# Kernel optimization log

Hardware: AMD Instinct MI355X
Metric: run time of the kernel (lower is better)

The kernel has to match this reference:

```python
"""Hybrid YOCO-style decoder trunk: multi-head latent attention (MLA) layers first, then
MoBA block-sparse attention layers that all read ONE shared key/value set computed from the
residual stream after the last MLA layer. Each layer is a single gated mixer sub-layer
(Mamba-style SiLU gate path from the same input projection), with DeepNorm post-LayerNorm:
    x <- LayerNorm(alpha * x + mixer(x)),  alpha = (2*DEPTH)^(1/4).

Inputs:  x (BATCH, SEQ, D_MODEL) float32 plus the learned parameters built in setup_inputs().
Output:  (BATCH, SEQ, D_MODEL).
"""
import jax, jax.numpy as jnp
from jax import lax

D_MODEL = 1024
BATCH = 16
SEQ = 2048
DEPTH = 2

N_A = DEPTH // 2
N_B = DEPTH - N_A

H_A = 16
NOPE_A = 64
ROPE_A = 32
V_A = 64
Q_LORA = 768
KV_LORA = 256
WIDTH_A = H_A * V_A
QBLOCK = 128

H_B = 16
HD_B = 64
WIDTH_B = H_B * HD_B
MOBA_BLOCK = 256
MOBA_TOPK = 3
QCHUNK = 8

THETA = 10000.0
LN_EPS = 1e-5
RMS_EPS = 1e-6
ALPHA = (2 * DEPTH) ** 0.25
BETA = (8 * DEPTH) ** (-0.25)


def rope_tables(seq, dim):
    inv = THETA ** (-jnp.arange(0, dim, 2, dtype=jnp.float32) / dim)
    ang = jnp.arange(seq, dtype=jnp.float32)[:, None] * inv[None, :]
    ang = jnp.concatenate([ang, ang], axis=-1)
    return jnp.cos(ang), jnp.sin(ang)


def apply_rope(x, cos, sin):
    x1, x2 = jnp.split(x, 2, axis=-1)
    rot = jnp.concatenate([-x2, x1], axis=-1)
    return (x * cos + rot * sin).astype(x.dtype)


def layer_norm(x, g, b):
    xf = x.astype(jnp.float32)
    mu = jnp.mean(xf, axis=-1, keepdims=True)
    var = jnp.mean(jnp.square(xf - mu), axis=-1, keepdims=True)
    return ((xf - mu) * lax.rsqrt(var + LN_EPS) * g + b).astype(x.dtype)


def rms_norm(x, g):
    xf = x.astype(jnp.float32)
    return (xf * lax.rsqrt(jnp.mean(jnp.square(xf), axis=-1, keepdims=True) + RMS_EPS) * g).astype(x.dtype)


def mla_mixer(x, w_in, q_norm, kv_norm, w_uq, w_ukv, w_o, cos, sin):
    """Gated multi-head latent attention, causal. x: (B,S,D) -> (B,S,D)."""
    B, S, _ = x.shape
    h = x @ w_in
    c_q, c_kv, k_rope, gate = jnp.split(h, [Q_LORA, Q_LORA + KV_LORA, Q_LORA + KV_LORA + ROPE_A], axis=-1)
    q = (rms_norm(c_q, q_norm) @ w_uq).reshape(B, S, H_A, NOPE_A + ROPE_A)
    q_nope = q[..., :NOPE_A]
    q_rope = apply_rope(q[..., NOPE_A:], cos[None, :, None, :], sin[None, :, None, :])
    kv = (rms_norm(c_kv, kv_norm) @ w_ukv).reshape(B, S, H_A, NOPE_A + V_A)
    k_nope, v = kv[..., :NOPE_A], kv[..., NOPE_A:]
    k_rope = apply_rope(k_rope, cos[None], sin[None])
    scale = (NOPE_A + ROPE_A) ** -0.5
    outs = []
    for i in range(S // QBLOCK):
        q0, kend = i * QBLOCK, (i + 1) * QBLOCK
        s = (jnp.einsum('bqhd,bkhd->bhqk', q_nope[:, q0:kend], k_nope[:, :kend])
             + jnp.einsum('bqhr,bkr->bhqk', q_rope[:, q0:kend], k_rope[:, :kend])).astype(jnp.float32) * scale
        q_pos = q0 + jnp.arange(QBLOCK)
        mask = jnp.arange(kend)[None, :] <= q_pos[:, None]
        p = jax.nn.softmax(jnp.where(mask, s, -jnp.inf), axis=-1).astype(v.dtype)
        outs.append(jnp.einsum('bhqk,bkhd->bqhd', p, v[:, :kend]))
    o = jnp.concatenate(outs, axis=1).reshape(B, S, WIDTH_A)
    return (o * jax.nn.silu(gate)) @ w_o


def moba_shared_kv(x, w_kv, cos, sin):
    """Shared key/value side of every MoBA layer, from the stream after the last MLA layer.
    Returns key blocks, value blocks (B,H,NB,BLOCK,HD) and block-mean keys (B,H,NB,HD)."""
    B, S, _ = x.shape
    kv = x @ w_kv
    k = kv[..., :WIDTH_B].reshape(B, S, H_B, HD_B)
    v = kv[..., WIDTH_B:].reshape(B, S, H_B, HD_B)
    k = apply_rope(k, cos[None, :, None, :], sin[None, :, None, :])
    nb = -(-S // MOBA_BLOCK)
    pad = nb * MOBA_BLOCK - S
    k = jnp.pad(k, ((0, 0), (0, pad), (0, 0), (0, 0)))
    v = jnp.pad(v, ((0, 0), (0, pad), (0, 0), (0, 0)))
    k_blocks = k.reshape(B, nb, MOBA_BLOCK, H_B, HD_B).transpose(0, 3, 1, 2, 4)
    v_blocks = v.reshape(B, nb, MOBA_BLOCK, H_B, HD_B).transpose(0, 3, 1, 2, 4)
    cnt = jnp.clip(S - jnp.arange(nb) * MOBA_BLOCK, 1, MOBA_BLOCK).astype(jnp.float32)
    k_mean = (jnp.sum(k_blocks.astype(jnp.float32), axis=3) / cnt[:, None]).astype(k.dtype)
    return k_blocks, v_blocks, k_mean


def moba_mixer(x, k_blocks, v_blocks, k_mean, w_in, w_o, cos, sin):
    """Gated MoBA attention over the shared K/V. x: (B,S,D) -> (B,S,D)."""
    B, S, _ = x.shape
    nb = k_blocks.shape[2]
    h = x @ w_in
    q, gate = h[..., :WIDTH_B], h[..., WIDTH_B:]
    q = apply_rope(q.reshape(B, S, H_B, HD_B), cos[None, :, None, :], sin[None, :, None, :])
    q = q.transpose(0, 2, 1, 3)
    gs = jnp.einsum('bhsd,bhnd->bhsn', q, k_mean).astype(jnp.float32)
    q_blk = jnp.arange(S) // MOBA_BLOCK
    past = jnp.arange(nb)[None, :] < q_blk[:, None]
    gs = jnp.where(past, gs, -jnp.inf)
    topk = min(MOBA_TOPK, nb)
    _, idx = lax.top_k(gs, topk)
    valid = idx < q_blk[:, None]
    n_chunks = S // QCHUNK
    q_c = q.reshape(B, H_B, n_chunks, QCHUNK, HD_B).transpose(2, 0, 1, 3, 4)
    idx_c = idx.reshape(B, H_B, n_chunks, QCHUNK, topk).transpose(2, 0, 1, 3, 4)
    valid_c = valid.reshape(B, H_B, n_chunks, QCHUNK, topk).transpose(2, 0, 1, 3, 4)
    starts = jnp.arange(n_chunks, dtype=jnp.int32) * QCHUNK
    b_ix = jnp.arange(B)[:, None, None, None]
    h_ix = jnp.arange(H_B)[None, :, None, None]
    scale = HD_B ** -0.5

    def attend(args):
        qq, ii, vv, start = args
        k_sel = k_blocks[b_ix, h_ix, ii]
        v_sel = v_blocks[b_ix, h_ix, ii]
        qb = start // MOBA_BLOCK
        k_own = lax.dynamic_index_in_dim(k_blocks, qb, axis=2, keepdims=False)
        v_own = lax.dynamic_index_in_dim(v_blocks, qb, axis=2, keepdims=False)
        s_sel = jnp.einsum('bhcd,bhctkd->bhctk', qq, k_sel).astype(jnp.float32) * scale
        s_sel = jnp.where(vv[..., None], s_sel, -jnp.inf).reshape(B, H_B, QCHUNK, topk * MOBA_BLOCK)
        s_own = jnp.einsum('bhcd,bhkd->bhck', qq, k_own).astype(jnp.float32) * scale
        k_pos = qb * MOBA_BLOCK + jnp.arange(MOBA_BLOCK)
        q_pos = start + jnp.arange(QCHUNK)
        s_own = jnp.where(k_pos[None, :] <= q_pos[:, None], s_own, -jnp.inf)
        p = jax.nn.softmax(jnp.concatenate([s_sel, s_own], axis=-1), axis=-1).astype(qq.dtype)
        p_sel = p[..., :topk * MOBA_BLOCK].reshape(B, H_B, QCHUNK, topk, MOBA_BLOCK)
        p_own = p[..., topk * MOBA_BLOCK:]
        return (jnp.einsum('bhctk,bhctkd->bhcd', p_sel, v_sel)
                + jnp.einsum('bhck,bhkd->bhcd', p_own, v_own))

    o = lax.map(attend, (q_c, idx_c, valid_c, starts))
    o = o.transpose(1, 0, 3, 2, 4).reshape(B, S, WIDTH_B)
    return (o * jax.nn.silu(gate)) @ w_o


def setup_inputs(seed: int = 0) -> dict:
    key = jax.random.key(seed)
    ks = jax.random.split(key, 14)

    def nrm(k, shape, fan_in, scale=1.0):
        return jax.random.normal(k, shape, jnp.float32) * (scale * fan_in ** -0.5)

    x = jax.random.normal(ks[0], (BATCH, SEQ, D_MODEL), jnp.float32)
    mla_w_in = nrm(ks[1], (N_A, D_MODEL, Q_LORA + KV_LORA + ROPE_A + WIDTH_A), D_MODEL)
    mla_q_norm = 1.0 + 0.02 * jax.random.normal(ks[2], (N_A, Q_LORA), jnp.float32)
    mla_kv_norm = 1.0 + 0.02 * jax.random.normal(ks[3], (N_A, KV_LORA), jnp.float32)
    mla_w_uq = nrm(ks[4], (N_A, Q_LORA, H_A * (NOPE_A + ROPE_A)), Q_LORA)
    mla_w_ukv = nrm(ks[5], (N_A, KV_LORA, H_A * (NOPE_A + V_A)), KV_LORA)
    mla_w_o = nrm(ks[6], (N_A, WIDTH_A, D_MODEL), WIDTH_A, BETA)
    moba_w_kv = nrm(ks[7], (D_MODEL, 2 * WIDTH_B), D_MODEL)
    moba_w_in = nrm(ks[8], (N_B, D_MODEL, 2 * WIDTH_B), D_MODEL)
    moba_w_o = nrm(ks[9], (N_B, WIDTH_B, D_MODEL), WIDTH_B, BETA)
    ln_g = 1.0 + 0.02 * jax.random.normal(ks[10], (DEPTH, D_MODEL), jnp.float32)
    ln_b = 0.02 * jax.random.normal(ks[11], (DEPTH, D_MODEL), jnp.float32)
    return {"x": x, "mla_w_in": mla_w_in, "mla_q_norm": mla_q_norm, "mla_kv_norm": mla_kv_norm,
            "mla_w_uq": mla_w_uq, "mla_w_ukv": mla_w_ukv, "mla_w_o": mla_w_o,
            "moba_w_kv": moba_w_kv, "moba_w_in": moba_w_in, "moba_w_o": moba_w_o,
            "ln_g": ln_g, "ln_b": ln_b}


def reference(x, mla_w_in, mla_q_norm, mla_kv_norm, mla_w_uq, mla_w_ukv, mla_w_o,
              moba_w_kv, moba_w_in, moba_w_o, ln_g, ln_b):
    S = x.shape[1]
    cos_a, sin_a = rope_tables(S, ROPE_A)
    cos_b, sin_b = rope_tables(S, HD_B)
    shared = None
    for layer in range(DEPTH):
        if layer < N_A:
            y = mla_mixer(x, mla_w_in[layer], mla_q_norm[layer], mla_kv_norm[layer],
                          mla_w_uq[layer], mla_w_ukv[layer], mla_w_o[layer], cos_a, sin_a)
        else:
            if shared is None:
                shared = moba_shared_kv(x, moba_w_kv, cos_b, sin_b)
            j = layer - N_A
            y = moba_mixer(x, shared[0], shared[1], shared[2], moba_w_in[j], moba_w_o[j], cos_b, sin_b)
        x = layer_norm(ALPHA * x + y, ln_g[layer], ln_b[layer])
    return x
```

## Files before the change

kernel.hip:

```cpp
#include <hip/hip_runtime.h>
#include <hip/hip_cooperative_groups.h>
#include <cstdio>
#include <cstdint>
namespace cg = cooperative_groups;
namespace pg8 {
#define PG8_LAS __attribute__((address_space(3)))
typedef unsigned short bf16_t;
typedef short bf16x8 __attribute__((ext_vector_type(8)));
typedef float f32x4 __attribute__((ext_vector_type(4)));
typedef unsigned u32x4 __attribute__((ext_vector_type(4)));
constexpr int BM = 256, BK = 64, HALF = 128, HTB = HALF * BK * 2  , STAGE_BYTES = 8 * HTB, NXCD = 8, WGM = 8;

__host__ __device__ __forceinline__ int lds_byte(int r, int c) { const int st = (r >> 4) * 2 + (c >> 5), rr = r & 15, cc = c & 31, ob = rr * 64 + cc * 2; return st * 1024 + (ob ^ (((ob >> 9) & 1) << 5)); }
__host__ __device__ __forceinline__ void stage_rc(int b, int& R, int& C) { const int st = b / 1024, sb = b % 1024, swz = sb ^ (((sb >> 9) & 1) << 5); R = (st >> 1) * 16 + swz / 64; C = (st & 1) * 32 + (swz % 64) / 2; }
__host__ __device__ __forceinline__ int perm32(int rho) { const int n = rho >> 4, i = rho & 15; return 8 * (i >> 2) + 4 * n + (i & 3); }

struct Unit { int pm, pn; };
struct Gemm { const bf16_t* A; const bf16_t* Bt; int M, N, K; };

struct StaticOrder {
    int nM, nN, nwg, G, c;
    __host__ __device__ void init(int M, int N, int G_, int c_) { nM = M / BM; nN = N / BM; nwg = nM * nN; G = G_; c = c_; }
    __host__ __device__ bool next(int i, Unit& u) const {
        const long L = (long)i * G + c; if (L >= nwg) return false;
        int wgid = (int)L; { const int q = nwg / NXCD, r = nwg % NXCD, xcd = wgid % NXCD, off = wgid / NXCD; wgid = (xcd < r ? xcd * (q + 1) : r * (q + 1) + (xcd - r) * q) + off; }
        const int nig = WGM * nN, gid = wgid / nig, fm = gid * WGM, gsz = (nM - fm) < WGM ? (nM - fm) : WGM;
        u.pm = fm + ((wgid % nig) % gsz); u.pn = (wgid % nig) / gsz; return true;
    }
    __device__ __forceinline__ void a_ready(const Unit&) const {}
    __device__ __forceinline__ void done(const Unit&) const {}
};

__device__ __forceinline__ unsigned cvt_pk_bf16(float lo, float hi) { unsigned r; asm volatile("v_cvt_pk_bf16_f32 %0, %1, %2" : "=v"(r) : "v"(lo), "v"(hi)); return r; }
typedef unsigned u32x2 __attribute__((ext_vector_type(2)));
__device__ __forceinline__ void st_bf16x4(bf16_t* p, f32x4 v) { u32x2 w; w.x = cvt_pk_bf16(v[0], v[1]); w.y = cvt_pk_bf16(v[2], v[3]); *(u32x2*)p = w; }
__device__ __forceinline__ float silu_f(float v) { return v * __builtin_amdgcn_rcpf(1.0f + __builtin_amdgcn_exp2f(-1.4426950408889634f * v)); }
__device__ __forceinline__ f32x4 silu4(f32x4 v) { return (f32x4){silu_f(v[0]), silu_f(v[1]), silu_f(v[2]), silu_f(v[3])}; }


struct Epi1 {
    static constexpr bool PERM = false, AFTER_DRAIN = false;
    bf16_t* cq; bf16_t* ckv; bf16_t* gate; bf16_t* krope; float* ssq; const float* cosA; const float* sinA;
    __device__ __forceinline__ void operator()(const f32x4 (&acc)[2][2][4][2], const Unit& u, int wr, int wc, int fr, int fq) const {
        const int pn = u.pn;
#pragma unroll
        for (int ai = 0; ai < 2; ++ai)
#pragma unroll
            for (int m = 0; m < 4; ++m) {
                const int row = u.pm * BM + ai * HALF + wr * 64 + m * 16 + fr;
                if (pn < 4) {
                    float s = 0.f;
                    bf16_t* dst = (pn < 3) ? cq + (size_t)row * 768 + pn * 256 : ckv + (size_t)row * 256;
#pragma unroll
                    for (int bj = 0; bj < 2; ++bj)
#pragma unroll
                        for (int n = 0; n < 2; ++n) { const f32x4 v = acc[ai][bj][m][n]; s += (v[0] * v[0] + v[1] * v[1]) + (v[2] * v[2] + v[3] * v[3]);
                            st_bf16x4(dst + bj * HALF + wc * 32 + n * 16 + 4 * fq, v); }
                    s += __shfl_xor(s, 16); s += __shfl_xor(s, 32);
                    if (fq == 0) ssq[(size_t)row * 16 + pn * 4 + wc] = s;
                } else if (pn < 8) {
                    bf16_t* dst = gate + (size_t)row * 1024 + (pn - 4) * 256;
#pragma unroll
                    for (int bj = 0; bj < 2; ++bj)
#pragma unroll
                        for (int n = 0; n < 2; ++n) st_bf16x4(dst + bj * HALF + wc * 32 + n * 16 + 4 * fq, silu4(acc[ai][bj][m][n]));
                } else if (wc == 0) {
                    const int pos = row & 2047;
                    const f32x4 c = *(const f32x4*)(cosA + pos * 16 + 4 * fq), sn = *(const f32x4*)(sinA + pos * 16 + 4 * fq);
                    const f32x4 v0 = acc[ai][0][m][0], v1 = acc[ai][0][m][1];
                    st_bf16x4(krope + (size_t)row * 32 + 4 * fq, v0 * c - v1 * sn);
                    st_bf16x4(krope + (size_t)row * 32 + 16 + 4 * fq, v1 * c + v0 * sn);
                }
            }
    }
};
struct Epi2 {
    static constexpr bool PERM = false, AFTER_DRAIN = false;
    bf16_t* Q; const float* ssq; const float* cosA; const float* sinA; float qs;
    __device__ __forceinline__ void operator()(const f32x4 (&acc)[2][2][4][2], const Unit& u, int wr, int wc, int fr, int fq) const {
#pragma unroll
        for (int ai = 0; ai < 2; ++ai)
#pragma unroll
            for (int m = 0; m < 4; ++m) {
                const int row = u.pm * BM + ai * HALF + wr * 64 + m * 16 + fr;
                const f32x4* sp = (const f32x4*)(ssq + (size_t)row * 16);
                const f32x4 s0 = sp[0], s1 = sp[1], s2 = sp[2];
                const float t = ((s0[0] + s0[1]) + (s0[2] + s0[3])) + ((s1[0] + s1[1]) + (s1[2] + s1[3])) + ((s2[0] + s2[1]) + (s2[2] + s2[3]));
                const float sc = qs / sqrtf(t * (1.0f / 768.0f) + 1e-6f);
                const int pos = row & 2047;
                bf16_t* dst = Q + (size_t)row * 1536 + u.pn * 256 + wc * 32 + 4 * fq;
#pragma unroll
                for (int bj = 0; bj < 2; ++bj) {
                    const int g = u.pn * 8 + bj * 4 + wc;
                    const f32x4 v0 = acc[ai][bj][m][0] * sc, v1 = acc[ai][bj][m][1] * sc;
                    if (g % 3 == 2) {
                        const f32x4 c = *(const f32x4*)(cosA + pos * 16 + 4 * fq), sn = *(const f32x4*)(sinA + pos * 16 + 4 * fq);
                        st_bf16x4(dst + bj * HALF, v0 * c - v1 * sn); st_bf16x4(dst + bj * HALF + 16, v1 * c + v0 * sn);
                    } else { st_bf16x4(dst + bj * HALF, v0); st_bf16x4(dst + bj * HALF + 16, v1); }
                }
            }
    }
};
struct Epi3 {
    static constexpr bool PERM = false, AFTER_DRAIN = false;
    bf16_t* K; bf16_t* V; const float* ssq;
    __device__ __forceinline__ void operator()(const f32x4 (&acc)[2][2][4][2], const Unit& u, int wr, int wc, int fr, int fq) const {
#pragma unroll
        for (int ai = 0; ai < 2; ++ai)
#pragma unroll
            for (int m = 0; m < 4; ++m) {
                const int row = u.pm * BM + ai * HALF + wr * 64 + m * 16 + fr;
                const f32x4 s3 = *(const f32x4*)(ssq + (size_t)row * 16 + 12);
                const float sc = 1.0f / sqrtf(((s3[0] + s3[1]) + (s3[2] + s3[3])) * (1.0f / 256.0f) + 1e-6f);
                bf16_t* dst = ((u.pn < 4) ? K : V) + (size_t)row * 1024 + (u.pn & 3) * 256 + wc * 32 + 4 * fq;
#pragma unroll
                for (int bj = 0; bj < 2; ++bj)
#pragma unroll
                    for (int n = 0; n < 2; ++n) st_bf16x4(dst + bj * HALF + n * 16, acc[ai][bj][m][n] * sc);
            }
    }
};
struct Epi4 {
    static constexpr bool PERM = false, AFTER_DRAIN = false;
    const float* res; float* out; float alpha;
    __device__ __forceinline__ void operator()(const f32x4 (&acc)[2][2][4][2], const Unit& u, int wr, int wc, int fr, int fq) const {
#pragma unroll
        for (int ai = 0; ai < 2; ++ai)
#pragma unroll
            for (int m = 0; m < 4; ++m) {
                const size_t off = (size_t)(u.pm * BM + ai * HALF + wr * 64 + m * 16 + fr) * 1024 + u.pn * 256 + wc * 32 + 4 * fq;
#pragma unroll
                for (int bj = 0; bj < 2; ++bj)
#pragma unroll
                    for (int n = 0; n < 2; ++n) { const f32x4 r = *(const f32x4*)(res + off + bj * HALF + n * 16); *(f32x4*)(out + off + bj * HALF + n * 16) = r * alpha + acc[ai][bj][m][n]; }
            }
    }
};
struct Epi5 {
    static constexpr bool PERM = false, AFTER_DRAIN = false;
    bf16_t* K; bf16_t* V; bf16_t* Q; bf16_t* gate; const float* cosB; const float* sinB; float qs;
    __device__ __forceinline__ void operator()(const f32x4 (&acc)[2][2][4][2], const Unit& u, int wr, int wc, int fr, int fq) const {
        const int sect = u.pn >> 2, pq = u.pn & 3;
#pragma unroll
        for (int ai = 0; ai < 2; ++ai)
#pragma unroll
            for (int m = 0; m < 4; ++m) {
                const int row = u.pm * BM + ai * HALF + wr * 64 + m * 16 + fr;
                if (sect == 0 || sect == 2) {
                    const int pos = row & 2047, d1 = 16 * (wc & 1) + 4 * fq;
                    const f32x4 c = *(const f32x4*)(cosB + pos * 32 + d1), sn = *(const f32x4*)(sinB + pos * 32 + d1);
                    const float sc = (sect == 2) ? qs : 1.0f;
                    bf16_t* dst = ((sect == 0) ? K : Q) + (size_t)row * 1024 + pq * 256 + (wc >> 1) * 64 + d1;
#pragma unroll
                    for (int bj = 0; bj < 2; ++bj) { const f32x4 v0 = acc[ai][bj][m][0] * sc, v1 = acc[ai][bj][m][1] * sc;
                        st_bf16x4(dst + bj * HALF, v0 * c - v1 * sn); st_bf16x4(dst + bj * HALF + 32, v1 * c + v0 * sn); }
                } else {
                    bf16_t* dst = ((sect == 1) ? V : gate) + (size_t)row * 1024 + pq * 256 + wc * 32 + 4 * fq;
#pragma unroll
                    for (int bj = 0; bj < 2; ++bj)
#pragma unroll
                        for (int n = 0; n < 2; ++n) st_bf16x4(dst + bj * HALF + n * 16, (sect == 1) ? acc[ai][bj][m][n] : silu4(acc[ai][bj][m][n]));
                }
            }
    }
};

template <class Epi, class Sched, bool ALIGN_EPI = false, bool SP2 = false>
__device__ __forceinline__ void gemm_phase(PG8_LAS unsigned char* lds, const Gemm g, const Sched& S, const Epi& E) {
    const int tid = threadIdx.x, wid = __builtin_amdgcn_readfirstlane(tid >> 6), lane = tid & 63, wr = wid >> 2, wc = wid & 3, fr = lane & 15, fq = lane >> 4;
    const int K = g.K, nt = K / BK;
    unsigned voffA[2], voffB[2];
#pragma unroll
    for (int i = 0; i < 2; ++i) { int R, C; stage_rc(tid * 16 + i * 8192, R, C); const int Rb = Epi::PERM ? ((R & ~31) + perm32(R & 31)) : R;
        voffA[i] = (unsigned)(R * K + C) * 2u; voffB[i] = (unsigned)(Rb * K + C) * 2u; }
    const size_t kstep = (size_t)(BK * 2);
    const size_t hstep = (size_t)HALF * K * 2;
    const size_t tstep = 2 * hstep;
    const unsigned ldsw = (unsigned)wid * 1024u;
    const int aoff = lds_byte(wr * 64 + fr, fq * 8), boff = lds_byte(wc * 32 + fr, fq * 8);
#define PG8_SA(b, h) (((b) * 2 + (h)) * HTB)
#define PG8_SB(b, h) ((4 + (b) * 2 + (h)) * HTB)
#define PG8_STAGE(bufoff, gbase, voff) do { _Pragma("unroll") for (int _i = 0; _i < 2; ++_i) \
        __builtin_amdgcn_global_load_lds((const unsigned*)((const char*)(gbase) + (voff)[_i]), (PG8_LAS unsigned*)(lds + (bufoff) + ldsw + _i * 8192), 16, 0, 0); } while (0)
#define PG8_LDA(dst, b, h) do { _Pragma("unroll") for (int m = 0; m < 4; ++m) _Pragma("unroll") for (int k = 0; k < 2; ++k) dst[m][k] = *(const PG8_LAS bf16x8*)(lds + PG8_SA(b, h) + aoff + m * 2048 + k * 1024); } while (0)
#define PG8_LDB(dst, b, h) do { _Pragma("unroll") for (int n = 0; n < 2; ++n) _Pragma("unroll") for (int k = 0; k < 2; ++k) dst[n][k] = *(const PG8_LAS bf16x8*)(lds + PG8_SB(b, h) + boff + n * 2048 + k * 1024); } while (0)
#define PG8_MMA(ai, bj, At, Bt) do { __builtin_amdgcn_s_setprio(1); _Pragma("unroll") for (int m = 0; m < 4; ++m) _Pragma("unroll") for (int n = 0; n < 2; ++n) _Pragma("unroll") for (int k = 0; k < 2; ++k) \
        acc[ai][bj][m][n] = __builtin_amdgcn_mfma_f32_16x16x32_bf16(Bt[n][k], At[m][k], acc[ai][bj][m][n], 0, 0, 0); __builtin_amdgcn_s_setprio(0); } while (0)
#define PG8_WAIT_V(n) asm volatile("s_waitcnt vmcnt(" #n ")" ::: "memory")
#define PG8_WAIT_L(n) asm volatile("s_waitcnt lgkmcnt(" #n ")" ::: "memory")
#define PG8_BAR __builtin_amdgcn_s_barrier()
#define PG8_SCHED __builtin_amdgcn_sched_barrier(0)
    Unit cur, nxt; int ui = 0;
    if (!S.next(0, cur)) return;
    f32x4 acc[2][2][4][2];
#pragma unroll
    for (int a = 0; a < 2; ++a)
#pragma unroll
        for (int b = 0; b < 2; ++b)
#pragma unroll
            for (int m = 0; m < 4; ++m)
#pragma unroll
                for (int n = 0; n < 2; ++n) acc[a][b][m][n] = (f32x4){0.f, 0.f, 0.f, 0.f};
    bf16x8 At[4][2], B0[2][2], B1[2][2];
    const char* cA = (const char*)g.A + (size_t)cur.pm * tstep; const char* cB = (const char*)g.Bt + (size_t)cur.pn * tstep;
    S.a_ready(cur);
    if constexpr (SP2) {
        PG8_STAGE(PG8_SB(0, 0), cB, voffB); PG8_STAGE(PG8_SB(0, 1), cB + hstep, voffB); PG8_STAGE(PG8_SA(0, 0), cA, voffA); PG8_STAGE(PG8_SA(0, 1), cA + hstep, voffA);
        if (wr == 1) PG8_BAR;
        PG8_WAIT_V(2); PG8_BAR;
        PG8_STAGE(PG8_SB(1, 0), cB + kstep, voffB); PG8_STAGE(PG8_SA(1, 0), cA + kstep, voffA); PG8_STAGE(PG8_SB(1, 1), cB + hstep + kstep, voffB);
        PG8_WAIT_V(6); PG8_BAR;
    } else {
        PG8_STAGE(PG8_SB(0, 0), cB, voffB); PG8_STAGE(PG8_SA(0, 0), cA, voffA); PG8_STAGE(PG8_SB(0, 1), cB + hstep, voffB); PG8_STAGE(PG8_SA(0, 1), cA + hstep, voffA);
        if (wr == 1) PG8_BAR;
        PG8_WAIT_V(4); PG8_BAR;
        PG8_STAGE(PG8_SB(1, 0), cB + kstep, voffB); PG8_STAGE(PG8_SA(1, 0), cA + kstep, voffA); PG8_STAGE(PG8_SB(1, 1), cB + hstep + kstep, voffB);
        PG8_WAIT_V(6); PG8_BAR;
    }
    for (;;) {
        const bool has_next = S.next(ui + 1, nxt);
        const char* nA = has_next ? (const char*)g.A + (size_t)nxt.pm * tstep : cA; const char* nB = has_next ? (const char*)g.Bt + (size_t)nxt.pn * tstep : cB;
        for (int t = 0; t < nt; t += 2) {
            const bool last = (t == nt - 2);
            const char* a1 = cA + (size_t)(t + 1) * kstep;
            const char* a2 = last ? nA : cA + (size_t)(t + 2) * kstep; const char* b2 = last ? nB : cB + (size_t)(t + 2) * kstep;
            const char* a3 = a2 + kstep; const char* b3 = b2 + kstep;
            if (last && has_next) S.a_ready(nxt);
            if constexpr (SP2) {
            PG8_LDB(B0, 0, 0); PG8_LDB(B1, 0, 1); PG8_SCHED; PG8_LDA(At, 0, 0); PG8_STAGE(PG8_SA(1, 1), a1 + hstep, voffA);
            PG8_WAIT_V(8); PG8_WAIT_L(0); PG8_BAR; PG8_MMA(0, 0, At, B0); PG8_MMA(0, 1, At, B1); PG8_BAR; PG8_SCHED;
            PG8_LDA(At, 0, 1); PG8_STAGE(PG8_SB(0, 0), b2, voffB); PG8_STAGE(PG8_SB(0, 1), b2 + hstep, voffB); PG8_STAGE(PG8_SA(0, 0), a2, voffA);
            PG8_WAIT_V(8); PG8_WAIT_L(0); PG8_BAR; PG8_MMA(1, 0, At, B0); PG8_MMA(1, 1, At, B1); PG8_BAR; PG8_SCHED;
            PG8_LDB(B0, 1, 0); PG8_LDB(B1, 1, 1); PG8_SCHED; PG8_LDA(At, 1, 0); PG8_STAGE(PG8_SA(0, 1), a2 + hstep, voffA);
            PG8_WAIT_V(8); PG8_WAIT_L(0); PG8_BAR; PG8_MMA(0, 0, At, B0); PG8_MMA(0, 1, At, B1); PG8_BAR; PG8_SCHED;
            PG8_LDA(At, 1, 1); PG8_STAGE(PG8_SB(1, 0), b3, voffB); PG8_STAGE(PG8_SB(1, 1), b3 + hstep, voffB); PG8_STAGE(PG8_SA(1, 0), a3, voffA);
            PG8_WAIT_V(8); PG8_WAIT_L(0); PG8_BAR; PG8_MMA(1, 0, At, B0); PG8_MMA(1, 1, At, B1); PG8_BAR; PG8_SCHED;
            } else {
            PG8_LDB(B0, 0, 0); PG8_SCHED; PG8_LDA(At, 0, 0); PG8_STAGE(PG8_SA(1, 1), a1 + hstep, voffA);
            PG8_WAIT_L(8); PG8_BAR; PG8_WAIT_L(0); PG8_MMA(0, 0, At, B0); PG8_BAR; PG8_SCHED;
            PG8_LDB(B1, 0, 1); PG8_STAGE(PG8_SB(0, 0), b2, voffB);
            PG8_BAR; PG8_WAIT_L(0); PG8_MMA(0, 1, At, B1); PG8_BAR;
            PG8_LDA(At, 0, 1); PG8_STAGE(PG8_SA(0, 0), a2, voffA);
            PG8_BAR; PG8_WAIT_L(0); PG8_MMA(1, 0, At, B0); PG8_BAR; PG8_SCHED;
            PG8_STAGE(PG8_SB(0, 1), b2 + hstep, voffB);
            PG8_WAIT_V(6); PG8_BAR; PG8_MMA(1, 1, At, B1); PG8_BAR;
            PG8_LDB(B0, 1, 0); PG8_SCHED; PG8_LDA(At, 1, 0); PG8_STAGE(PG8_SA(0, 1), a2 + hstep, voffA);
            PG8_WAIT_L(8); PG8_BAR; PG8_WAIT_L(0); PG8_MMA(0, 0, At, B0); PG8_BAR; PG8_SCHED;
            PG8_LDB(B1, 1, 1); PG8_STAGE(PG8_SB(1, 0), b3, voffB);
            PG8_BAR; PG8_WAIT_L(0); PG8_MMA(0, 1, At, B1); PG8_BAR;
            PG8_LDA(At, 1, 1); PG8_STAGE(PG8_SA(1, 0), a3, voffA);
            PG8_BAR; PG8_WAIT_L(0); PG8_MMA(1, 0, At, B0); PG8_BAR; PG8_SCHED;
            PG8_STAGE(PG8_SB(1, 1), b3 + hstep, voffB);
            PG8_WAIT_V(6); PG8_BAR; PG8_MMA(1, 1, At, B1); PG8_BAR;
            }
        }
        if constexpr (ALIGN_EPI) { if (wr == 0) PG8_BAR; }
        if constexpr (!Epi::AFTER_DRAIN) { E(acc, cur, wr, wc, fr, fq); S.done(cur); }
        if (!has_next) break;
#pragma unroll
        for (int a = 0; a < 2; ++a)
#pragma unroll
            for (int b = 0; b < 2; ++b)
#pragma unroll
                for (int m = 0; m < 4; ++m)
#pragma unroll
                    for (int n = 0; n < 2; ++n) acc[a][b][m][n] = (f32x4){0.f, 0.f, 0.f, 0.f};
        cur = nxt; cA = nA; cB = nB; ++ui;
        if constexpr (ALIGN_EPI) { if (wr == 1) PG8_BAR; }
    }
    PG8_WAIT_V(0);
    if constexpr (!ALIGN_EPI) { if (wr == 0) PG8_BAR; }
    PG8_BAR;
    if constexpr (Epi::AFTER_DRAIN) { E.fused(acc, cur, wr, wc, fr, fq, lds, wid, lane); S.done(cur); }
#undef PG8_SA
#undef PG8_SB
#undef PG8_STAGE
#undef PG8_LDA
#undef PG8_LDB
#undef PG8_MMA
#undef PG8_WAIT_V
#undef PG8_WAIT_L
#undef PG8_BAR
#undef PG8_SCHED
}
}

#define LAS __attribute__((address_space(3)))
typedef unsigned short bf16;
typedef short bf16x8 __attribute__((ext_vector_type(8)));
typedef short s16x4 __attribute__((ext_vector_type(4)));
typedef float f32x4 __attribute__((ext_vector_type(4)));
typedef float f32x16 __attribute__((ext_vector_type(16)));
typedef unsigned u32x4 __attribute__((ext_vector_type(4)));
typedef unsigned u32x2 __attribute__((ext_vector_type(2)));

constexpr int NB = 16, SEQ = 2048, DMODEL = 1024, MT = NB * SEQ, NHEAD = 16;
constexpr float ALPHA = 1.4142135623730951f;
constexpr float LOG2E = 1.4426950408889634f;
constexpr float QS_A = 0.10206207261596575f * LOG2E;
constexpr float QS_B = 0.125f * LOG2E;
constexpr size_t MiB = 1u << 20;
constexpr size_t WS_W1T = 0, WS_WUQT = 5 * MiB, WS_WUKVT = 8 * MiB, WS_WOT = 9 * MiB, WS_W5T = 11 * MiB, WS_WO2T = 19 * MiB;
constexpr size_t WS_TAB = 21 * MiB, WS_KMEAN = 22 * MiB, WS_SSQ = 23 * MiB, WS_KROPE = 25 * MiB;
constexpr size_t WS_XB = 32 * MiB, WS_CQ = 96 * MiB, WS_CKV = 144 * MiB, WS_GATE = 160 * MiB, WS_Q = 224 * MiB, WS_K = 320 * MiB, WS_V = 384 * MiB, WS_END = 448 * MiB;
constexpr int LDS_BYTES = 131072 + 1024;
constexpr int NWAVES = 8;

__device__ __forceinline__ float bf2f(short s) { return __uint_as_float(((unsigned)(unsigned short)s) << 16); }
__device__ __forceinline__ unsigned f2bf(float f) { unsigned u = __builtin_bit_cast(unsigned, f); return (u + 0x7fffu + ((u >> 16) & 1u)) >> 16; }
__device__ __forceinline__ unsigned pk2(float lo, float hi) { return f2bf(lo) | (f2bf(hi) << 16); }
__device__ __forceinline__ unsigned cvtpk(float lo, float hi) { unsigned r; asm volatile("v_cvt_pk_bf16_f32 %0, %1, %2" : "=v"(r) : "v"(lo), "v"(hi)); return r; }
__device__ __forceinline__ float wave_sum(float v) {
#pragma unroll
    for (int o = 1; o < 64; o <<= 1) v += __shfl_xor(v, o);
    return v;
}

__device__ __forceinline__ int crow(int r, int hi) { return (r & 3) + 8 * (r >> 2) + 4 * hi; }
typedef short v4i16_t __attribute__((ext_vector_type(4)));
__device__ __forceinline__ s16x4 vtr(const LAS unsigned char* p) { return __builtin_bit_cast(s16x4, __builtin_amdgcn_ds_read_tr16_b64_v4i16((LAS v4i16_t*)p)); }

template <int DQK, bool MOBA>
__device__ __forceinline__ void attn_unit(LAS unsigned char* lds, int b, int h, int qb,
                                          const bf16* __restrict__ Q, int ldq, const bf16* __restrict__ K, const bf16* __restrict__ KR,
                                          const bf16* __restrict__ V, bf16* G, const float* __restrict__ kmean) {
    constexpr int NKS = DQK / 16, NCH = DQK / 8, KBUF = NCH * 1024, OFF_V = 2 * KBUF, VBUF = 8192;
    const int tid = threadIdx.x, lane = tid & 63, r32 = lane & 31, hi = lane >> 5;
    const int wid = __builtin_amdgcn_readfirstlane(tid >> 6);
    const size_t rowbase = (size_t)b * SEQ;
    const int q0 = qb * 256;
    bf16x8 qr[NKS];
    {
        const bf16* qp = Q + (rowbase + q0 + wid * 32 + r32) * (size_t)ldq + h * DQK + hi * 8;
#pragma unroll
        for (int ks = 0; ks < NKS; ++ks) qr[ks] = *(const bf16x8*)(qp + ks * 16);
    }
    unsigned sel = 0u;
    if (MOBA) {
        float gs[7];
#pragma unroll
        for (int j = 0; j < 7; ++j) {
            float a = -INFINITY;
            if (j < qb) {
                const float* km = kmean + ((size_t)(b * NHEAD + h) * 8 + j) * 64 + hi * 8;
                float s = 0.f;
#pragma unroll
                for (int ks = 0; ks < NKS; ++ks) {
                    const f32x4 k0 = *(const f32x4*)(km + ks * 16), k1 = *(const f32x4*)(km + ks * 16 + 4);
                    s += bf2f(qr[ks][0]) * k0[0] + bf2f(qr[ks][1]) * k0[1] + bf2f(qr[ks][2]) * k0[2] + bf2f(qr[ks][3]) * k0[3];
                    s += bf2f(qr[ks][4]) * k1[0] + bf2f(qr[ks][5]) * k1[1] + bf2f(qr[ks][6]) * k1[2] + bf2f(qr[ks][7]) * k1[3];
                }
                a = s + __shfl_xor(s, 32);
            }
            gs[j] = a;
        }
#pragma unroll
        for (int k = 0; k < 3; ++k) {
            float best = -INFINITY; int bi = -1;
#pragma unroll
            for (int j = 0; j < 7; ++j) { const bool c = (((sel >> j) & 1u) == 0u) && (gs[j] > best); best = c ? gs[j] : best; bi = c ? j : bi; }
            if (bi >= 0) sel |= 1u << bi;
        }
    }
    const int skey = tid >> 3, sch = tid & 7;
    const bf16* kg = K + (rowbase + skey) * 1024 + h * 64 + sch * 8;
    const bf16* vg = V + (rowbase + skey) * 1024 + h * 64 + sch * 8;
    const unsigned kdst = sch * 1024 + ((skey ^ sch) * 16);
    const unsigned vdst = OFF_V + ((sch >> 2) * 4 + (skey >> 4)) * 1024 + (skey & 15) * 64 + (sch & 3) * 16;
    const int rkey = (tid >> 2) & 63, rch = tid & 3;
    const bf16* rg = (DQK == 96) ? KR + (rowbase + rkey) * 32 + rch * 8 : nullptr;
    const unsigned rdst = (8 + rch) * 1024 + ((rkey ^ rch) * 16);
    const bool rope_loader = (DQK == 96) && (tid < 256);
    const unsigned kread = r32 * 16;
    const unsigned vread = OFF_V + ((lane >> 4) & 1) * 32 + (lane & 3) * 8 + (4 * hi + ((lane & 15) >> 2)) * 64;

    const int NT = 4 * qb + 4;
#define TILE_OF(i) (MOBA ? (((i) < 4) ? 4 * qb + (i) : (i) - 4) : (i))

    u32x4 kst, vst, rst;
    {
        const int t0 = TILE_OF(0);
        kst = *(const u32x4*)(kg + (size_t)t0 * 64 * 1024); vst = *(const u32x4*)(vg + (size_t)t0 * 64 * 1024);
        if (rope_loader) rst = *(const u32x4*)(rg + (size_t)t0 * 64 * 32);
        *(LAS u32x4*)(lds + kdst) = kst; *(LAS u32x4*)(lds + vdst) = vst;
        if (rope_loader) *(LAS u32x4*)(lds + rdst) = rst;
    }
    __syncthreads();
    float mrow = -INFINITY, lrow = 0.f;
    f32x16 o0 = {}, o1 = {};
    for (int i = 0; i < NT; ++i) {
        const int t = TILE_OF(i);
        const int st = i & 1;
        if (i + 1 < NT) {
            const int tn = TILE_OF(i + 1);
            kst = *(const u32x4*)(kg + (size_t)tn * 64 * 1024); vst = *(const u32x4*)(vg + (size_t)tn * 64 * 1024);
            if (rope_loader) rst = *(const u32x4*)(rg + (size_t)tn * 64 * 32);
        }
        const int bt = t - 4 * qb;
        const bool needed = (bt < 0) || (64 * bt <= 32 * wid + 31);
        if (needed) {
            const LAS unsigned char* kb = lds + st * KBUF;
            f32x16 p0 = {}, p1 = {};
#pragma unroll
            for (int ks = 0; ks < NKS; ++ks) {
                const int c = 2 * ks + hi;
                const LAS unsigned char* ka = kb + c * 1024 + ((r32 ^ (c & 7)) * 16);
                const bf16x8 a0 = *(const LAS bf16x8*)(ka), a1 = *(const LAS bf16x8*)(ka + 512);
                p0 = __builtin_amdgcn_mfma_f32_32x32x16_bf16(a0, qr[ks], p0, 0, 0, 0);
                p1 = __builtin_amdgcn_mfma_f32_32x32x16_bf16(a1, qr[ks], p1, 0, 0, 0);
            }
            if (bt >= 0) {
                if (64 * bt + 63 > 32 * wid) {
                    const int qrel = 32 * wid + r32;
#pragma unroll
                    for (int r = 0; r < 16; ++r) { const int kv = 64 * bt + crow(r, hi); if (kv > qrel) p0[r] = -INFINITY; if (kv + 32 > qrel) p1[r] = -INFINITY; }
                }
            } else if (MOBA) {
                if (((sel >> (t >> 2)) & 1u) == 0u) {
#pragma unroll
                    for (int r = 0; r < 16; ++r) { p0[r] = -INFINITY; p1[r] = -INFINITY; }
                }
            }
            float rm = fmaxf(p0[0], p1[0]);
#pragma unroll
            for (int r = 1; r < 16; ++r) rm = fmaxf(rm, fmaxf(p0[r], p1[r]));
            rm = fmaxf(rm, __shfl_xor(rm, 32));
            const float mn = fmaxf(mrow, rm);
            const float mu = (mn == -INFINITY) ? 0.f : mn;
            const float f = __builtin_amdgcn_exp2f(mrow - mu);
            mrow = mn;
            lrow *= f;
#pragma unroll
            for (int r = 0; r < 16; ++r) { o0[r] *= f; o1[r] *= f; }
            float ls = 0.f;
#pragma unroll
            for (int r = 0; r < 16; ++r) { p0[r] = __builtin_amdgcn_exp2f(p0[r] - mu); p1[r] = __builtin_amdgcn_exp2f(p1[r] - mu); ls += p0[r] + p1[r]; }
            lrow += ls;
            bf16x8 pw[4];
            { u32x4 w;
              w.x = cvtpk(p0[0], p0[1]); w.y = cvtpk(p0[2], p0[3]); w.z = cvtpk(p0[4], p0[5]); w.w = cvtpk(p0[6], p0[7]); pw[0] = __builtin_bit_cast(bf16x8, w);
              w.x = cvtpk(p0[8], p0[9]); w.y = cvtpk(p0[10], p0[11]); w.z = cvtpk(p0[12], p0[13]); w.w = cvtpk(p0[14], p0[15]); pw[1] = __builtin_bit_cast(bf16x8, w);
              w.x = cvtpk(p1[0], p1[1]); w.y = cvtpk(p1[2], p1[3]); w.z = cvtpk(p1[4], p1[5]); w.w = cvtpk(p1[6], p1[7]); pw[2] = __builtin_bit_cast(bf16x8, w);
              w.x = cvtpk(p1[8], p1[9]); w.y = cvtpk(p1[10], p1[11]); w.z = cvtpk(p1[12], p1[13]); w.w = cvtpk(p1[14], p1[15]); pw[3] = __builtin_bit_cast(bf16x8, w); }
            const LAS unsigned char* vb = lds + vread + st * VBUF;
#pragma unroll
            for (int ks = 0; ks < 4; ++ks) {
                const s16x4 a_lo = vtr(vb + ks * 1024), a_hi = vtr(vb + ks * 1024 + 512);
                const s16x4 b_lo = vtr(vb + 4096 + ks * 1024), b_hi = vtr(vb + 4096 + ks * 1024 + 512);
                const bf16x8 va = (bf16x8){a_lo[0], a_lo[1], a_lo[2], a_lo[3], a_hi[0], a_hi[1], a_hi[2], a_hi[3]};
                const bf16x8 vb8 = (bf16x8){b_lo[0], b_lo[1], b_lo[2], b_lo[3], b_hi[0], b_hi[1], b_hi[2], b_hi[3]};
                o0 = __builtin_amdgcn_mfma_f32_32x32x16_bf16(va, pw[ks], o0, 0, 0, 0);
                o1 = __builtin_amdgcn_mfma_f32_32x32x16_bf16(vb8, pw[ks], o1, 0, 0, 0);
            }
        }
        if (i + 1 < NT) {
            const unsigned so = (st ^ 1);
            *(LAS u32x4*)(lds + so * KBUF + kdst) = kst; *(LAS u32x4*)(lds + so * VBUF + vdst) = vst;
            if (rope_loader) *(LAS u32x4*)(lds + so * KBUF + rdst) = rst;
        }
        __syncthreads();
    }
    lrow += __shfl_xor(lrow, 32);
    const float inv = 1.0f / lrow;
    bf16* gp = G + (rowbase + q0 + wid * 32 + r32) * 1024 + h * 64 + 4 * hi;
#pragma unroll
    for (int g = 0; g < 4; ++g) {
        const u32x2 g0 = *(const u32x2*)(gp + 8 * g), g1 = *(const u32x2*)(gp + 32 + 8 * g);
        u32x2 w0, w1;
        w0.x = cvtpk(o0[4 * g] * inv * __uint_as_float(g0.x << 16), o0[4 * g + 1] * inv * __uint_as_float(g0.x & 0xffff0000u));
        w0.y = cvtpk(o0[4 * g + 2] * inv * __uint_as_float(g0.y << 16), o0[4 * g + 3] * inv * __uint_as_float(g0.y & 0xffff0000u));
        w1.x = cvtpk(o1[4 * g] * inv * __uint_as_float(g1.x << 16), o1[4 * g + 1] * inv * __uint_as_float(g1.x & 0xffff0000u));
        w1.y = cvtpk(o1[4 * g + 2] * inv * __uint_as_float(g1.y << 16), o1[4 * g + 3] * inv * __uint_as_float(g1.y & 0xffff0000u));
        *(u32x2*)(gp + 8 * g) = w0; *(u32x2*)(gp + 32 + 8 * g) = w1;
    }
}
#undef TILE_OF

__device__ __forceinline__ int swap45(int d) { return (d & 15) | ((d & 16) << 1) | ((d & 32) >> 1); }
__device__ __forceinline__ void transpose_item(const float* __restrict__ W, int K, int Nsrc, bf16* WT, LAS float* scr, int k0, int n0, int srccol, const float* __restrict__ kscale, int lane) {
#pragma unroll 8
    for (int i = 0; i < 32; ++i) { const int kk = 2 * i + (lane >> 5);
        float v = (srccol >= 0) ? W[(size_t)(k0 + kk) * Nsrc + srccol] : 0.f;
        if (kscale) v *= kscale[k0 + kk];
        scr[kk * 33 + (lane & 31)] = v; }
    asm volatile("s_waitcnt lgkmcnt(0)" ::: "memory");
    const int c = lane & 7;
#pragma unroll
    for (int j = 0; j < 4; ++j) { const int n = (lane >> 3) + 8 * j; const LAS float* s = scr + (8 * c) * 33 + n;
        u32x4 o; o.x = pk2(s[0 * 33], s[1 * 33]); o.y = pk2(s[2 * 33], s[3 * 33]); o.z = pk2(s[4 * 33], s[5 * 33]); o.w = pk2(s[6 * 33], s[7 * 33]);
        *(u32x4*)(WT + (size_t)(n0 + n) * K + k0 + 8 * c) = o; }
    asm volatile("s_waitcnt lgkmcnt(0)" ::: "memory");
}

struct Args { const float* in[12]; float* out; unsigned char* ws; int ph_lo, ph_hi; };

__device__ __forceinline__ void prep_phase(const Args& a, LAS unsigned char* lds, int gw, int NGW, int wave, int lane) {
    unsigned char* ws = a.ws;
    LAS float* scr = (LAS float*)(lds + wave * 16384);
    const float* w_in = a.in[1]; const float* qn = a.in[2]; const float* kvn = a.in[3]; const float* w_uq = a.in[4]; const float* w_ukv = a.in[5]; const float* w_o = a.in[6];
    const float* w_kv = a.in[7]; const float* w_in2 = a.in[8]; const float* w_o2 = a.in[9];
    constexpr int I0 = 16 * 72, I1 = 12 * 48, I2 = 4 * 64, I3 = 16 * 32, I4 = 16 * 128, I5 = 16 * 32, NIT = I0 + I1 + I2 + I3 + I4 + I5;
    for (int it = gw; it < NIT; it += NGW) {
        int r = it; const int li = lane & 31;
        if (r < I0) { const int nb = r % 72, kb = r / 72, p = nb * 32 + li; const int sc = (p < 1024) ? p : (p < 2048) ? p + 32 : (p < 2080) ? p - 1024 : -1;
            transpose_item(w_in, 1024, 2080, (bf16*)(ws + WS_W1T), scr, kb * 64, nb * 32, sc, nullptr, lane); continue; } r -= I0;
        if (r < I1) { const int nb = r % 48, kb = r / 48; transpose_item(w_uq, 768, 1536, (bf16*)(ws + WS_WUQT), scr, kb * 64, nb * 32, nb * 32 + li, qn, lane); continue; } r -= I1;
        if (r < I2) { const int nb = r % 64, kb = r / 64, p = nb * 32 + li, pp = p & 1023; const int sc = (pp >> 6) * 128 + ((p >= 1024) ? 64 : 0) + (pp & 63);
            transpose_item(w_ukv, 256, 2048, (bf16*)(ws + WS_WUKVT), scr, kb * 64, nb * 32, sc, kvn, lane); continue; } r -= I2;
        if (r < I3) { const int nb = r % 32, kb = r / 32; transpose_item(w_o, 1024, 1024, (bf16*)(ws + WS_WOT), scr, kb * 64, nb * 32, nb * 32 + li, nullptr, lane); continue; } r -= I3;
        if (r < I4) { const int nb = r % 128, kb = r / 128, p = nb * 32 + li, sect = p >> 10, pp = p & 1023;
            const float* src = (sect < 2) ? w_kv : w_in2;
            const int sc = (sect == 0 || sect == 2) ? ((pp & ~63) | swap45(pp & 63)) : 1024 + pp;
            transpose_item(src, 1024, 2048, (bf16*)(ws + WS_W5T), scr, kb * 64, nb * 32, sc, nullptr, lane); continue; } r -= I4;
        { const int nb = r % 32, kb = r / 32; transpose_item(w_o2, 1024, 1024, (bf16*)(ws + WS_WO2T), scr, kb * 64, nb * 32, nb * 32 + li, nullptr, lane); }
    }
    {
        const float* x = a.in[0]; bf16* xb = (bf16*)(ws + WS_XB);
        const size_t gt = (size_t)gw * 64 + lane, NTH = (size_t)NGW * 64;
        for (size_t i = gt; i < (size_t)MT * DMODEL / 8; i += NTH) {
            const f32x4 v0 = *(const f32x4*)(x + i * 8), v1 = *(const f32x4*)(x + i * 8 + 4);
            u32x4 o; o.x = pk2(v0[0], v0[1]); o.y = pk2(v0[2], v0[3]); o.z = pk2(v1[0], v1[1]); o.w = pk2(v1[2], v1[3]);
            *(u32x4*)(xb + i * 8) = o;
        }
    }
    {
        float* tab = (float*)(ws + WS_TAB);
        const int gt = gw * 64 + lane, NTH = NGW * 64;
        for (int i = gt; i < 2048 * 48; i += NTH) {
            int pos, fi; float ex; float* cp; float* sp;
            if (i < 2048 * 16) { pos = i >> 4; fi = i & 15; ex = (float)(2 * fi) / 32.0f; cp = tab + i; sp = tab + 2048 * 16 + i; }
            else { const int j = i - 2048 * 16; pos = j >> 5; fi = j & 31; ex = (float)(2 * fi) / 64.0f; cp = tab + 2048 * 32 + j; sp = tab + 2048 * 32 + 2048 * 32 + j; }
            const float inv = __builtin_amdgcn_exp2f(-ex * 13.287712379549449f);
            const float ang = (float)pos * inv;
            const double rev = (double)ang * 0.15915494309189535; const double fr = rev - __builtin_floor(rev);
            *cp = __builtin_amdgcn_cosf((float)fr); *sp = __builtin_amdgcn_sinf((float)fr);
        }
    }
}

__device__ __forceinline__ void ln_phase(const float* z, float* outf, bf16* outb, const float* __restrict__ g, const float* __restrict__ bt, int gw, int NGW, int lane) {
    f32x4 gg[4], bb[4];
#pragma unroll
    for (int j = 0; j < 4; ++j) { gg[j] = *(const f32x4*)(g + 4 * lane + 256 * j); bb[j] = *(const f32x4*)(bt + 4 * lane + 256 * j); }
    for (int m = gw; m < MT; m += NGW) {
        const f32x4* xr = (const f32x4*)(z + (size_t)m * DMODEL) + lane;
        f32x4 v[4]; float s = 0.f;
#pragma unroll
        for (int j = 0; j < 4; ++j) { v[j] = xr[64 * j]; s += (v[j][0] + v[j][1]) + (v[j][2] + v[j][3]); }
        const float mean = wave_sum(s) * (1.f / DMODEL); float s2 = 0.f;
#pragma unroll
        for (int j = 0; j < 4; ++j) { v[j] = v[j] - mean; s2 += (v[j][0] * v[j][0] + v[j][1] * v[j][1]) + (v[j][2] * v[j][2] + v[j][3] * v[j][3]); }
        const float rstd = 1.f / sqrtf(wave_sum(s2) * (1.f / DMODEL) + 1e-5f);
        f32x4* orow = (f32x4*)(outf + (size_t)m * DMODEL) + lane;
#pragma unroll
        for (int j = 0; j < 4; ++j) { const f32x4 o = v[j] * rstd * gg[j] + bb[j]; orow[64 * j] = o;
            if (outb) { u32x2 w; w.x = pk2(o[0], o[1]); w.y = pk2(o[2], o[3]); *(u32x2*)(outb + (size_t)m * DMODEL + 4 * lane + 256 * j) = w; } }
    }
}

__device__ __forceinline__ void kmean_phase(const bf16* __restrict__ K, float* kmean, int gw, int NGW, int lane) {
    for (int it = gw; it < NB * 8 * NHEAD; it += NGW) {
        const int h = it & 15, blk = (it >> 4) & 7, b = it >> 7;
        const bf16* kp = K + ((size_t)b * SEQ + blk * 256 + (lane >> 3)) * 1024 + h * 64 + (lane & 7) * 8;
        float acc[8];
#pragma unroll
        for (int j = 0; j < 8; ++j) acc[j] = 0.f;
#pragma unroll 4
        for (int p = 0; p < 32; ++p) { const bf16x8 v = *(const bf16x8*)(kp + (size_t)p * 8 * 1024);
#pragma unroll
            for (int j = 0; j < 8; ++j) acc[j] += bf2f(v[j]); }
#pragma unroll
        for (int j = 0; j < 8; ++j) { float s = acc[j]; s += __shfl_xor(s, 8); s += __shfl_xor(s, 16); s += __shfl_xor(s, 32); acc[j] = s * (1.0f / 256.0f); }
        if (lane < 8) { float* o = kmean + ((size_t)(b * NHEAD + h) * 8 + blk) * 64 + lane * 8;
            *(f32x4*)o = (f32x4){acc[0], acc[1], acc[2], acc[3]}; *(f32x4*)(o + 4) = (f32x4){acc[4], acc[5], acc[6], acc[7]}; }
    }
}

constexpr int NPHASE = 11;
__global__ void __launch_bounds__(NWAVES * 64, 2) mega_fwd(Args a) {
    extern __shared__ __attribute__((aligned(16))) unsigned char lds_raw[];
    LAS unsigned char* lds = (LAS unsigned char*)lds_raw;
    cg::grid_group grid = cg::this_grid();
    const int tid = threadIdx.x, lane = tid & 63, wave = __builtin_amdgcn_readfirstlane(tid >> 6);
    const int G = gridDim.x, bx = blockIdx.x;
    const int vcu = (G % 8 == 0) ? (bx % 8) * (G / 8) + bx / 8 : bx;
    const int gw = vcu * NWAVES + wave, NGW = G * NWAVES;
    unsigned char* ws = a.ws;
    bf16* W1T = (bf16*)(ws + WS_W1T); bf16* WUQT = (bf16*)(ws + WS_WUQT); bf16* WUKVT = (bf16*)(ws + WS_WUKVT); bf16* WOT = (bf16*)(ws + WS_WOT);
    bf16* W5T = (bf16*)(ws + WS_W5T); bf16* WO2T = (bf16*)(ws + WS_WO2T);
    float* tab = (float*)(ws + WS_TAB); const float* cosA = tab; const float* sinA = tab + 2048 * 16; const float* cosB = tab + 2048 * 32; const float* sinB = tab + 2048 * 64;
    float* kmean = (float*)(ws + WS_KMEAN); float* ssq = (float*)(ws + WS_SSQ); bf16* KROPE = (bf16*)(ws + WS_KROPE);
    bf16* XB = (bf16*)(ws + WS_XB); bf16* CQ = (bf16*)(ws + WS_CQ); bf16* CKV = (bf16*)(ws + WS_CKV); bf16* GATE = (bf16*)(ws + WS_GATE);
    bf16* QB = (bf16*)(ws + WS_Q); bf16* KB = (bf16*)(ws + WS_K); bf16* VB = (bf16*)(ws + WS_V);
    const int lo = a.ph_lo, hi = a.ph_hi;
#define IN(k) (lo <= (k) && (k) < hi)
#define SEAM(k) do { if (IN(k) && IN((k) + 1)) grid.sync(); } while (0)

    if (IN(0)) prep_phase(a, lds, gw, NGW, wave, lane);
    SEAM(0);
    if (IN(1)) {
        pg8::Gemm g{XB, W1T, MT, 2304, 1024}; pg8::StaticOrder S; S.init(MT, 2304, G, bx);
        pg8::Epi1 E{CQ, CKV, GATE, KROPE, ssq, cosA, sinA};
        pg8::gemm_phase<pg8::Epi1, pg8::StaticOrder, true, true>(lds, g, S, E);
    }
    SEAM(1);
    if (IN(2)) {
        { pg8::Gemm g{CQ, WUQT, MT, 1536, 768}; pg8::StaticOrder S; S.init(MT, 1536, G, bx);
          pg8::Epi2 E{QB, ssq, cosA, sinA, QS_A};
          pg8::gemm_phase<pg8::Epi2, pg8::StaticOrder, true, true>(lds, g, S, E); }
        { pg8::Gemm g{CKV, WUKVT, MT, 2048, 256}; pg8::StaticOrder S; S.init(MT, 2048, G, bx);
          pg8::Epi3 E{KB, VB, ssq};
          pg8::gemm_phase<pg8::Epi3, pg8::StaticOrder, true, true>(lds, g, S, E); }
    }
    SEAM(2);
    if (IN(3)) {
        for (int bh = vcu; bh < NB * NHEAD; bh += G)
            for (int qb = 7; qb >= 0; --qb) attn_unit<96, false>(lds, bh >> 4, bh & 15, qb, QB, 1536, KB, KROPE, VB, GATE, nullptr);
    }
    SEAM(3);
    if (IN(4)) {
        pg8::Gemm g{GATE, WOT, MT, 1024, 1024}; pg8::StaticOrder S; S.init(MT, 1024, G, bx);
        pg8::Epi4 E{a.in[0], a.out, ALPHA};
        pg8::gemm_phase<pg8::Epi4, pg8::StaticOrder, true, true>(lds, g, S, E);
    }
    SEAM(4);
    if (IN(5)) ln_phase(a.out, a.out, XB, a.in[10], a.in[11], gw, NGW, lane);
    SEAM(5);
    if (IN(6)) {
        pg8::Gemm g{XB, W5T, MT, 4096, 1024}; pg8::StaticOrder S; S.init(MT, 4096, G, bx);
        pg8::Epi5 E{KB, VB, QB, GATE, cosB, sinB, QS_B};
        pg8::gemm_phase<pg8::Epi5, pg8::StaticOrder, true, true>(lds, g, S, E);
    }
    SEAM(6);
    if (IN(7)) kmean_phase(KB, kmean, gw, NGW, lane);
    SEAM(7);
    if (IN(8)) {
        for (int bh = vcu; bh < NB * NHEAD; bh += G)
            for (int qb = 7; qb >= 0; --qb) attn_unit<64, true>(lds, bh >> 4, bh & 15, qb, QB, 1024, KB, nullptr, VB, GATE, kmean);
    }
    SEAM(8);
    if (IN(9)) {
        pg8::Gemm g{GATE, WO2T, MT, 1024, 1024}; pg8::StaticOrder S; S.init(MT, 1024, G, bx);
        pg8::Epi4 E{a.out, a.out, ALPHA};
        pg8::gemm_phase<pg8::Epi4, pg8::StaticOrder, true, true>(lds, g, S, E);
    }
    SEAM(9);
    if (IN(10)) ln_phase(a.out, a.out, nullptr, a.in[10] + 1024, a.in[11] + 1024, gw, NGW, lane);
#undef IN
#undef SEAM
}

#ifndef MK_PER_PHASE
#define MK_PER_PHASE 0
#endif
extern "C" void kernel_launch(void* const* d_in, const int* in_sizes, int n_in, void* d_out, int out_size, void* d_ws, size_t ws_size, hipStream_t stream) {
    static int grid = 0;
    if (grid == 0) {
        if (n_in != 12 || out_size != MT * DMODEL || ws_size < WS_END) { fprintf(stderr, "kernel_launch: unexpected shapes (n_in %d out %d ws %zu)\n", n_in, out_size, ws_size); grid = -1; return; }
        int dev = 0, cus = 0, per_cu = 0;
        hipGetDevice(&dev); hipDeviceGetAttribute(&cus, hipDeviceAttributeMultiprocessorCount, dev);
        if (hipFuncSetAttribute((const void*)mega_fwd, hipFuncAttributeMaxDynamicSharedMemorySize, LDS_BYTES) != hipSuccess) { fprintf(stderr, "hipFuncSetAttribute failed\n"); grid = -1; return; }
        if (hipOccupancyMaxActiveBlocksPerMultiprocessor(&per_cu, (const void*)mega_fwd, NWAVES * 64, LDS_BYTES) != hipSuccess || per_cu < 1) { fprintf(stderr, "occupancy query: %d\n", per_cu); per_cu = 1; }
        (void)hipGetLastError();
        grid = cus;
    }
    if (grid < 0) return;
    Args a{};
    for (int i = 0; i < 12; ++i) a.in[i] = (const float*)d_in[i];
    a.out = (float*)d_out; a.ws = (unsigned char*)d_ws;
#if MK_PER_PHASE
    for (int p = 0; p < NPHASE; ++p) { a.ph_lo = p; a.ph_hi = p + 1; hipLaunchKernelGGL(mega_fwd, dim3(grid), dim3(NWAVES * 64), LDS_BYTES, stream, a); }
#else
    a.ph_lo = 0; a.ph_hi = NPHASE;
    void* args[] = {&a};
    hipError_t e = hipLaunchCooperativeKernel((const void*)mega_fwd, dim3(grid), dim3(NWAVES * 64), args, LDS_BYTES, stream);
    if (e != hipSuccess) fprintf(stderr, "cooperative launch failed: %s (grid %d)\n", hipGetErrorString(e), grid);
#endif
}
```

Baseline: 1.861 ms.

## Rework attention pipeline with async LDS DMA, wave ping-pong, and XCD-aware grid barrier

Replaces the attention inner loop with a 4-stage global_load_lds DMA ring, splits waves into two groups that stagger the QK and PV halves, and uses a one-shot max with a shift instead of an online rescale. A checked fallback path handles overflow. Grid syncs are replaced with a custom hierarchical per-XCD atomic barrier, the attention work units are reordered across batch/head and query block, and output buffers are reassigned. The goal is to hide memory latency, balance the causal work, and cut barrier cost, at the price of much more complex code and a barrier memset on every launch.

```diff
diff --git a/kernel.hip b/kernel.hip
--- a/kernel.hip
+++ b/kernel.hip
@@ -303,7 +303,8 @@
 constexpr size_t WS_W1T = 0, WS_WUQT = 5 * MiB, WS_WUKVT = 8 * MiB, WS_WOT = 9 * MiB, WS_W5T = 11 * MiB, WS_WO2T = 19 * MiB;
 constexpr size_t WS_TAB = 21 * MiB, WS_KMEAN = 22 * MiB, WS_SSQ = 23 * MiB, WS_KROPE = 25 * MiB;
 constexpr size_t WS_XB = 32 * MiB, WS_CQ = 96 * MiB, WS_CKV = 144 * MiB, WS_GATE = 160 * MiB, WS_Q = 224 * MiB, WS_K = 320 * MiB, WS_V = 384 * MiB, WS_END = 448 * MiB;
-constexpr int LDS_BYTES = 131072 + 1024;
+constexpr size_t WS_BAR = 21 * MiB + 768 * 1024, BAR_BYTES = 16384;
+constexpr int LDS_BYTES = 131072 + 1024, LDS_BARST = 131072;
 constexpr int NWAVES = 8;
 
 __device__ __forceinline__ float bf2f(short s) { return __uint_as_float(((unsigned)(unsigned short)s) << 16); }
@@ -320,15 +321,132 @@
 typedef short v4i16_t __attribute__((ext_vector_type(4)));
 __device__ __forceinline__ s16x4 vtr(const LAS unsigned char* p) { return __builtin_bit_cast(s16x4, __builtin_amdgcn_ds_read_tr16_b64_v4i16((LAS v4i16_t*)p)); }
 
+__device__ __forceinline__ void glds16(const void* gsrc, unsigned lds_dst) { unsigned keep;
+    asm volatile("s_mov_b32 %0, m0\n\ts_mov_b32 m0, %2\n\ts_nop 0\n\tglobal_load_lds_dwordx4 %1, off\n\ts_mov_b32 m0, %0" : "=&s"(keep) : "v"(gsrc), "s"(lds_dst) : "memory"); }
+#define ATT_WAIT_BAR(N) asm volatile("s_waitcnt vmcnt(" #N ") lgkmcnt(0)\n\ts_barrier" ::: "memory")
+#define ATT_SBAR() __builtin_amdgcn_sched_barrier(0)
+
+__device__ __forceinline__ float max3_s(float a, float b, float c) { float r; asm("v_max3_f32 %0, %1, %2, %3" : "=v"(r) : "v"(a), "v"(b), "v"(c)); return r; }
+__device__ __forceinline__ float max2_s(float a, float b) { float r; asm("v_max_f32_e32 %0, %1, %2" : "=v"(r) : "v"(a), "v"(b)); return r; }
+__device__ __forceinline__ float add_s(float a, float b) { float r; asm("v_add_f32_e32 %0, %1, %2" : "=v"(r) : "v"(a), "v"(b)); return r; }
+template <int NKS>
+__device__ __forceinline__ void attn_qk(f32x16& p0, f32x16& p1, const f32x16& c, const bf16x8 (&qr)[NKS], const LAS unsigned char* ka) {
+    {   bf16x8 kf[NKS];
+#pragma unroll
+        for (int ks = 0; ks < NKS; ++ks) kf[ks] = *(const LAS bf16x8*)(ka + ks * 2048);
+        p0 = __builtin_amdgcn_mfma_f32_32x32x16_bf16(kf[0], qr[0], c, 0, 0, 0);
+#pragma unroll
+        for (int ks = 1; ks < NKS; ++ks) p0 = __builtin_amdgcn_mfma_f32_32x32x16_bf16(kf[ks], qr[ks], p0, 0, 0, 0); }
+    {   bf16x8 kf[NKS];
+#pragma unroll
+        for (int ks = 0; ks < NKS; ++ks) kf[ks] = *(const LAS bf16x8*)(ka + ks * 2048 + 512);
+        p1 = __builtin_amdgcn_mfma_f32_32x32x16_bf16(kf[0], qr[0], c, 0, 0, 0);
+#pragma unroll
+        for (int ks = 1; ks < NKS; ++ks) p1 = __builtin_amdgcn_mfma_f32_32x32x16_bf16(kf[ks], qr[ks], p1, 0, 0, 0); }
+}
+__device__ __forceinline__ void attn_band_mask(f32x16& p0, f32x16& p1, int bt, int wid, int r32, int hi) {
+    const int thr = 32 * wid + r32 - 64 * bt - 4 * hi;
+#pragma unroll
+    for (int r = 0; r < 16; ++r) { if (((r & 3) + 8 * (r >> 2)) > thr) p0[r] = -INFINITY; if (((r & 3) + 8 * (r >> 2)) + 32 > thr) p1[r] = -INFINITY; }
+}
+template <int NKS, int MODE>
+__device__ __forceinline__ void attn_h1(f32x16& p0, f32x16& p1, const f32x16& negm, const bf16x8 (&qr)[NKS], const LAS unsigned char* kb, int arg, int wid, int r32, int hi, unsigned sel) {
+    ATT_SBAR();
+    const LAS unsigned char* ka = kb + hi * 1024 + r32 * 16;
+    if (MODE == 2) {
+        const bool on = ((sel >> arg) & 1u) != 0u;
+        f32x16 cm;
+#pragma unroll
+        for (int r = 0; r < 16; ++r) cm[r] = on ? negm[r] : -INFINITY;
+        attn_qk<NKS>(p0, p1, cm, qr, ka);
+    } else {
+        attn_qk<NKS>(p0, p1, negm, qr, ka);
+        if (MODE == 1) attn_band_mask(p0, p1, arg, wid, r32, hi);
+    }
+}
+template <int NKS>
+__device__ __forceinline__ void attn_h1_first(f32x16& p0, f32x16& p1, f32x16& negm, const bf16x8 (&qr)[NKS], const LAS unsigned char* kb, int bt, int wid, int r32, int hi, float shift) {
+    const LAS unsigned char* ka = kb + hi * 1024 + r32 * 16;
+    attn_qk<NKS>(p0, p1, negm, qr, ka);
+    if (bt >= 0) attn_band_mask(p0, p1, bt, wid, r32, hi);
+    asm volatile("s_nop 15\n\ts_nop 7" : "+v"(p0), "+v"(p1));
+    float a = max3_s(p0[0], p0[1], p1[0]), b2 = max3_s(p0[2], p0[3], p1[1]);
+    a = max3_s(a, p1[2], p1[3]);
+#pragma unroll
+    for (int r = 4; r < 16; r += 4) { a = max3_s(a, p0[r], p0[r + 1]); b2 = max3_s(b2, p0[r + 2], p0[r + 3]); a = max3_s(a, p1[r], p1[r + 1]); b2 = max3_s(b2, p1[r + 2], p1[r + 3]); }
+    float rm = max2_s(a, b2);
+    { auto rr = __builtin_amdgcn_permlane32_swap(__float_as_uint(rm), __float_as_uint(rm), false, false); rm = max2_s(__uint_as_float(rr[0]), __uint_as_float(rr[1])); }
+    const float m0 = ((rm > -INFINITY) ? rm : 0.f) + shift;
+#pragma unroll
+    for (int r = 0; r < 16; ++r) { p0[r] -= m0; p1[r] -= m0; negm[r] = -m0; }
+    asm volatile("" : "+v"(negm));
+}
+__device__ __forceinline__ void attn_h2(f32x16& p0, f32x16& p1, f32x16& o0, f32x16& o1, float& lrow, const LAS unsigned char* vb) {
+    s16x4 vl[4], vh[4];
+#pragma unroll
+    for (int i = 0; i < 4; ++i) { vl[i] = vtr(vb + i * 1024); vh[i] = vtr(vb + i * 1024 + 512); }
+    ATT_SBAR();
+#pragma unroll
+    for (int r = 0; r < 16; ++r) { p0[r] = __builtin_amdgcn_exp2f(p0[r]); p1[r] = __builtin_amdgcn_exp2f(p1[r]); }
+    asm volatile("s_nop 1" : "+v"(p0), "+v"(p1));
+    float s0 = add_s(p0[0], p0[1]), s1 = add_s(p1[0], p1[1]), s2 = add_s(p0[2], p0[3]), s3 = add_s(p1[2], p1[3]);
+#pragma unroll
+    for (int r = 4; r < 16; r += 4) { s0 = add_s(s0, p0[r]); s1 = add_s(s1, p1[r]); s2 = add_s(s2, p0[r + 2]); s3 = add_s(s3, p1[r + 2]);
+        s0 = add_s(s0, p0[r + 1]); s1 = add_s(s1, p1[r + 1]); s2 = add_s(s2, p0[r + 3]); s3 = add_s(s3, p1[r + 3]); }
+    lrow = add_s(lrow, add_s(add_s(s0, s1), add_s(s2, s3)));
+    bf16x8 pw[4];
+    { u32x4 w;
+      w.x = cvtpk(p0[0], p0[1]); w.y = cvtpk(p0[2], p0[3]); w.z = cvtpk(p0[4], p0[5]); w.w = cvtpk(p0[6], p0[7]); pw[0] = __builtin_bit_cast(bf16x8, w);
+      w.x = cvtpk(p0[8], p0[9]); w.y = cvtpk(p0[10], p0[11]); w.z = cvtpk(p0[12], p0[13]); w.w = cvtpk(p0[14], p0[15]); pw[1] = __builtin_bit_cast(bf16x8, w);
+      w.x = cvtpk(p1[0], p1[1]); w.y = cvtpk(p1[2], p1[3]); w.z = cvtpk(p1[4], p1[5]); w.w = cvtpk(p1[6], p1[7]); pw[2] = __builtin_bit_cast(bf16x8, w);
+      w.x = cvtpk(p1[8], p1[9]); w.y = cvtpk(p1[10], p1[11]); w.z = cvtpk(p1[12], p1[13]); w.w = cvtpk(p1[14], p1[15]); pw[3] = __builtin_bit_cast(bf16x8, w); }
+    ATT_SBAR();
+    s16x4 wl[4], wh[4];
+#pragma unroll
+    for (int i = 0; i < 4; ++i) { wl[i] = vtr(vb + 4096 + i * 1024); wh[i] = vtr(vb + 4096 + i * 1024 + 512); }
+#pragma unroll
+    for (int ks = 0; ks < 4; ++ks) {
+        const bf16x8 va = (bf16x8){vl[ks][0], vl[ks][1], vl[ks][2], vl[ks][3], vh[ks][0], vh[ks][1], vh[ks][2], vh[ks][3]};
+        o0 = __builtin_amdgcn_mfma_f32_32x32x16_bf16(va, pw[ks], o0, 0, 0, 0);
+    }
+#pragma unroll
+    for (int ks = 0; ks < 4; ++ks) {
+        const bf16x8 vb8 = (bf16x8){wl[ks][0], wl[ks][1], wl[ks][2], wl[ks][3], wh[ks][0], wh[ks][1], wh[ks][2], wh[ks][3]};
+        o1 = __builtin_amdgcn_mfma_f32_32x32x16_bf16(vb8, pw[ks], o1, 0, 0, 0);
+    }
+    ATT_SBAR();
+}
+
+#ifndef ATT_SHIFT0
+#define ATT_SHIFT0 0.0f
+#endif
 template <int DQK, bool MOBA>
-__device__ __forceinline__ void attn_unit(LAS unsigned char* lds, int b, int h, int qb,
+__device__ __forceinline__ bool attn_unit(LAS unsigned char* lds, int b, int h, int qb, float shift,
                                           const bf16* __restrict__ Q, int ldq, const bf16* __restrict__ K, const bf16* __restrict__ KR,
-                                          const bf16* __restrict__ V, bf16* G, const float* __restrict__ kmean) {
-    constexpr int NKS = DQK / 16, NCH = DQK / 8, KBUF = NCH * 1024, OFF_V = 2 * KBUF, VBUF = 8192;
-    const int tid = threadIdx.x, lane = tid & 63, r32 = lane & 31, hi = lane >> 5;
+                                          const bf16* __restrict__ V, const bf16* __restrict__ G, bf16* __restrict__ OG, const float* __restrict__ kmean) {
+    constexpr int NKS = DQK / 16, NCH = DQK / 8, KBYTES = NCH * 1024, STG = KBYTES + 8192;
+    int tid_ = threadIdx.x; asm volatile("" : "+v"(tid_));
+    const int tid = tid_, lane = tid & 63, r32 = lane & 31, hi = lane >> 5;
     const int wid = __builtin_amdgcn_readfirstlane(tid >> 6);
+    const bool grpB = wid >= 4;
     const size_t rowbase = (size_t)b * SEQ;
     const int q0 = qb * 256;
+    const int NT = 4 * qb + 4;
+#define TILE_OF(i) (MOBA ? (((i) < 4) ? 4 * qb + (i) : (i) - 4) : (i))
+    const unsigned lds0 = (unsigned)(uintptr_t)lds;
+    if (tid == 0) *(LAS unsigned*)(lds + 4 * STG) = 0u;
+    const bf16* ksrc = K + (rowbase + lane) * 1024 + h * 64 + wid * 8;
+    const bf16* vsrc = V + (rowbase + 16 * (wid & 3) + (lane >> 2)) * 1024 + h * 64 + (wid >> 2) * 32 + (lane & 3) * 8;
+    const bf16* rsrc = (DQK == 96) ? KR + (rowbase + lane) * 32 + (wid & 3) * 8 : nullptr;
+    const bool rope_w = (DQK == 96) && (wid < 4);
+#define DMA_TILE(t_, stage_) do { const unsigned sb_ = lds0 + (stage_) * STG; \
+        glds16(ksrc + (size_t)(t_) * 64 * 1024, (unsigned)__builtin_amdgcn_readfirstlane(sb_ + wid * 1024)); \
+        if (rope_w) glds16(rsrc + (size_t)(t_) * 64 * 32, (unsigned)__builtin_amdgcn_readfirstlane(sb_ + (8 + wid) * 1024)); \
+        glds16(vsrc + (size_t)(t_) * 64 * 1024, (unsigned)__builtin_amdgcn_readfirstlane(sb_ + KBYTES + wid * 1024)); } while (0)
+#define STEP_DMA(i_) do { if ((i_) + 2 < NT) DMA_TILE(TILE_OF((i_) + 2), ((i_) + 2) & 3); } while (0)
+#define STEP_WAIT(i_) do { if ((i_) + 2 < NT) { if (rope_w) ATT_WAIT_BAR(3); else ATT_WAIT_BAR(2); } else ATT_WAIT_BAR(0); } while (0)
+    DMA_TILE(TILE_OF(0), 0);
+    DMA_TILE(TILE_OF(1), 1);
     bf16x8 qr[NKS];
     {
         const bf16* qp = Q + (rowbase + q0 + wid * 32 + r32) * (size_t)ldq + h * DQK + hi * 8;
@@ -362,107 +480,36 @@
             if (bi >= 0) sel |= 1u << bi;
         }
     }
-    const int skey = tid >> 3, sch = tid & 7;
-    const bf16* kg = K + (rowbase + skey) * 1024 + h * 64 + sch * 8;
-    const bf16* vg = V + (rowbase + skey) * 1024 + h * 64 + sch * 8;
-    const unsigned kdst = sch * 1024 + ((skey ^ sch) * 16);
-    const unsigned vdst = OFF_V + ((sch >> 2) * 4 + (skey >> 4)) * 1024 + (skey & 15) * 64 + (sch & 3) * 16;
-    const int rkey = (tid >> 2) & 63, rch = tid & 3;
-    const bf16* rg = (DQK == 96) ? KR + (rowbase + rkey) * 32 + rch * 8 : nullptr;
-    const unsigned rdst = (8 + rch) * 1024 + ((rkey ^ rch) * 16);
-    const bool rope_loader = (DQK == 96) && (tid < 256);
-    const unsigned kread = r32 * 16;
-    const unsigned vread = OFF_V + ((lane >> 4) & 1) * 32 + (lane & 3) * 8 + (4 * hi + ((lane & 15) >> 2)) * 64;
-
-    const int NT = 4 * qb + 4;
-#define TILE_OF(i) (MOBA ? (((i) < 4) ? 4 * qb + (i) : (i) - 4) : (i))
-
-    u32x4 kst, vst, rst;
-    {
-        const int t0 = TILE_OF(0);
-        kst = *(const u32x4*)(kg + (size_t)t0 * 64 * 1024); vst = *(const u32x4*)(vg + (size_t)t0 * 64 * 1024);
-        if (rope_loader) rst = *(const u32x4*)(rg + (size_t)t0 * 64 * 32);
-        *(LAS u32x4*)(lds + kdst) = kst; *(LAS u32x4*)(lds + vdst) = vst;
-        if (rope_loader) *(LAS u32x4*)(lds + rdst) = rst;
-    }
-    __syncthreads();
-    float mrow = -INFINITY, lrow = 0.f;
-    f32x16 o0 = {}, o1 = {};
-    for (int i = 0; i < NT; ++i) {
-        const int t = TILE_OF(i);
-        const int st = i & 1;
-        if (i + 1 < NT) {
-            const int tn = TILE_OF(i + 1);
-            kst = *(const u32x4*)(kg + (size_t)tn * 64 * 1024); vst = *(const u32x4*)(vg + (size_t)tn * 64 * 1024);
-            if (rope_loader) rst = *(const u32x4*)(rg + (size_t)tn * 64 * 32);
-        }
-        const int bt = t - 4 * qb;
-        const bool needed = (bt < 0) || (64 * bt <= 32 * wid + 31);
-        if (needed) {
-            const LAS unsigned char* kb = lds + st * KBUF;
-            f32x16 p0 = {}, p1 = {};
-#pragma unroll
-            for (int ks = 0; ks < NKS; ++ks) {
-                const int c = 2 * ks + hi;
-                const LAS unsigned char* ka = kb + c * 1024 + ((r32 ^ (c & 7)) * 16);
-                const bf16x8 a0 = *(const LAS bf16x8*)(ka), a1 = *(const LAS bf16x8*)(ka + 512);
-                p0 = __builtin_amdgcn_mfma_f32_32x32x16_bf16(a0, qr[ks], p0, 0, 0, 0);
-                p1 = __builtin_amdgcn_mfma_f32_32x32x16_bf16(a1, qr[ks], p1, 0, 0, 0);
-            }
-            if (bt >= 0) {
-                if (64 * bt + 63 > 32 * wid) {
-                    const int qrel = 32 * wid + r32;
-#pragma unroll
-                    for (int r = 0; r < 16; ++r) { const int kv = 64 * bt + crow(r, hi); if (kv > qrel) p0[r] = -INFINITY; if (kv + 32 > qrel) p1[r] = -INFINITY; }
-                }
-            } else if (MOBA) {
-                if (((sel >> (t >> 2)) & 1u) == 0u) {
-#pragma unroll
-                    for (int r = 0; r < 16; ++r) { p0[r] = -INFINITY; p1[r] = -INFINITY; }
-                }
-            }
-            float rm = fmaxf(p0[0], p1[0]);
-#pragma unroll
-            for (int r = 1; r < 16; ++r) rm = fmaxf(rm, fmaxf(p0[r], p1[r]));
-            rm = fmaxf(rm, __shfl_xor(rm, 32));
-            const float mn = fmaxf(mrow, rm);
-            const float mu = (mn == -INFINITY) ? 0.f : mn;
-            const float f = __builtin_amdgcn_exp2f(mrow - mu);
-            mrow = mn;
-            lrow *= f;
-#pragma unroll
-            for (int r = 0; r < 16; ++r) { o0[r] *= f; o1[r] *= f; }
-            float ls = 0.f;
-#pragma unroll
-            for (int r = 0; r < 16; ++r) { p0[r] = __builtin_amdgcn_exp2f(p0[r] - mu); p1[r] = __builtin_amdgcn_exp2f(p1[r] - mu); ls += p0[r] + p1[r]; }
-            lrow += ls;
-            bf16x8 pw[4];
-            { u32x4 w;
-              w.x = cvtpk(p0[0], p0[1]); w.y = cvtpk(p0[2], p0[3]); w.z = cvtpk(p0[4], p0[5]); w.w = cvtpk(p0[6], p0[7]); pw[0] = __builtin_bit_cast(bf16x8, w);
-              w.x = cvtpk(p0[8], p0[9]); w.y = cvtpk(p0[10], p0[11]); w.z = cvtpk(p0[12], p0[13]); w.w = cvtpk(p0[14], p0[15]); pw[1] = __builtin_bit_cast(bf16x8, w);
-              w.x = cvtpk(p1[0], p1[1]); w.y = cvtpk(p1[2], p1[3]); w.z = cvtpk(p1[4], p1[5]); w.w = cvtpk(p1[6], p1[7]); pw[2] = __builtin_bit_cast(bf16x8, w);
-              w.x = cvtpk(p1[8], p1[9]); w.y = cvtpk(p1[10], p1[11]); w.z = cvtpk(p1[12], p1[13]); w.w = cvtpk(p1[14], p1[15]); pw[3] = __builtin_bit_cast(bf16x8, w); }
-            const LAS unsigned char* vb = lds + vread + st * VBUF;
-#pragma unroll
-            for (int ks = 0; ks < 4; ++ks) {
-                const s16x4 a_lo = vtr(vb + ks * 1024), a_hi = vtr(vb + ks * 1024 + 512);
-                const s16x4 b_lo = vtr(vb + 4096 + ks * 1024), b_hi = vtr(vb + 4096 + ks * 1024 + 512);
-                const bf16x8 va = (bf16x8){a_lo[0], a_lo[1], a_lo[2], a_lo[3], a_hi[0], a_hi[1], a_hi[2], a_hi[3]};
-                const bf16x8 vb8 = (bf16x8){b_lo[0], b_lo[1], b_lo[2], b_lo[3], b_hi[0], b_hi[1], b_hi[2], b_hi[3]};
-                o0 = __builtin_amdgcn_mfma_f32_32x32x16_bf16(va, pw[ks], o0, 0, 0, 0);
-                o1 = __builtin_amdgcn_mfma_f32_32x32x16_bf16(vb8, pw[ks], o1, 0, 0, 0);
-            }
-        }
-        if (i + 1 < NT) {
-            const unsigned so = (st ^ 1);
-            *(LAS u32x4*)(lds + so * KBUF + kdst) = kst; *(LAS u32x4*)(lds + so * VBUF + vdst) = vst;
-            if (rope_loader) *(LAS u32x4*)(lds + so * KBUF + rdst) = rst;
-        }
-        __syncthreads();
-    }
+    const unsigned vread = KBYTES + ((lane >> 4) & 1) * 32 + (lane & 3) * 8 + (4 * hi + ((lane & 15) >> 2)) * 64;
+    float lrow = 0.f;
+    float zf = 0.f; asm volatile("" : "+v"(zf));
+    f32x16 o0, o1, p0, p1, negm;
+#pragma unroll
+    for (int r = 0; r < 16; ++r) { o0[r] = zf; o1[r] = zf; p0[r] = zf; p1[r] = zf; negm[r] = zf; }
+    asm volatile("" : "+v"(negm));
+#pragma unroll
+    for (int ks = 0; ks < NKS; ++ks) asm volatile("" :: "v"(qr[ks]));
+    ATT_WAIT_BAR(0);
+#define SB(i_) (lds + ((i_) & 3) * STG)
+    STEP_DMA(0);
+    attn_h1_first<NKS>(p0, p1, negm, qr, SB(0), (MOBA || qb == 0) ? 0 : -1, wid, r32, hi, shift);
+    if (!grpB) attn_h2(p0, p1, o0, o1, lrow, SB(0) + vread);
+    STEP_WAIT(0);
+    const int seg = MOBA ? 4 : ((4 * qb > 1) ? 4 * qb : 1);
+#define ATT_LOOP(I0, I1, MODE, ARG) do { \
+        if (!grpB) { for (int i = (I0); i < (I1); ++i) { STEP_DMA(i); attn_h1<NKS, MODE>(p0, p1, negm, qr, SB(i), (ARG), wid, r32, hi, sel); attn_h2(p0, p1, o0, o1, lrow, SB(i) + vread); STEP_WAIT(i); } } \
+        else { for (int i = (I0); i < (I1); ++i) { STEP_DMA(i); attn_h2(p0, p1, o0, o1, lrow, SB(i - 1) + vread); attn_h1<NKS, MODE>(p0, p1, negm, qr, SB(i), (ARG), wid, r32, hi, sel); STEP_WAIT(i); } } } while (0)
+    if (MOBA) { ATT_LOOP(1, 4, 1, i); ATT_LOOP(4, NT, 2, (i - 4) >> 2); }
+    else { ATT_LOOP(1, seg, 0, 0); ATT_LOOP(seg, NT, 1, i - 4 * qb); }
+    if (grpB) attn_h2(p0, p1, o0, o1, lrow, SB(NT - 1) + vread);
+    ATT_WAIT_BAR(0);
     lrow += __shfl_xor(lrow, 32);
+    bool bad = !(lrow < 1.0e30f) || !(lrow > 0.f);
+#pragma unroll
+    for (int r = 0; r < 16; ++r) bad = bad || !(fabsf(o0[r]) < 1.0e36f) || !(fabsf(o1[r]) < 1.0e36f);
     const float inv = 1.0f / lrow;
-    bf16* gp = G + (rowbase + q0 + wid * 32 + r32) * 1024 + h * 64 + 4 * hi;
+    const bf16* gp = G + (rowbase + q0 + wid * 32 + r32) * 1024 + h * 64 + 4 * hi;
+    bf16* op = OG + (rowbase + q0 + wid * 32 + r32) * 1024 + h * 64 + 4 * hi;
 #pragma unroll
     for (int g = 0; g < 4; ++g) {
         const u32x2 g0 = *(const u32x2*)(gp + 8 * g), g1 = *(const u32x2*)(gp + 32 + 8 * g);
@@ -471,7 +518,25 @@
         w0.y = cvtpk(o0[4 * g + 2] * inv * __uint_as_float(g0.y << 16), o0[4 * g + 3] * inv * __uint_as_float(g0.y & 0xffff0000u));
         w1.x = cvtpk(o1[4 * g] * inv * __uint_as_float(g1.x << 16), o1[4 * g + 1] * inv * __uint_as_float(g1.x & 0xffff0000u));
         w1.y = cvtpk(o1[4 * g + 2] * inv * __uint_as_float(g1.y << 16), o1[4 * g + 3] * inv * __uint_as_float(g1.y & 0xffff0000u));
-        *(u32x2*)(gp + 8 * g) = w0; *(u32x2*)(gp + 32 + 8 * g) = w1;
+        *(u32x2*)(op + 8 * g) = w0; *(u32x2*)(op + 32 + 8 * g) = w1;
+    }
+    if (__any(bad) && lane == 0) *(LAS unsigned*)(lds + 4 * STG) = 1u;
+    __syncthreads();
+    const unsigned again = *(LAS unsigned*)(lds + 4 * STG);
+    __syncthreads();
+    return again != 0u;
+#undef DMA_TILE
+#undef STEP_DMA
+#undef STEP_WAIT
+#undef SB
+#undef ATT_LOOP
+}
+template <int DQK, bool MOBA>
+__device__ __forceinline__ void attn_unit_checked(LAS unsigned char* lds, int b, int h, int qb, const bf16* Q, int ldq, const bf16* K, const bf16* KR, const bf16* V, const bf16* G, bf16* OG, const float* kmean) {
+    float shift = ATT_SHIFT0;
+    for (int tries = 0; tries < 6; ++tries) {
+        if (!attn_unit<DQK, MOBA>(lds, b, h, qb, shift, Q, ldq, K, KR, V, G, OG, kmean)) break;
+        shift += 90.0f;
     }
 }
 #undef TILE_OF
@@ -576,27 +641,113 @@
     }
 }
 
+#define XB_TMO      128
+#define XB_XCNT(j)  (256  + 64 * (j))
+#define XB_XSUB(j)  (1280 + 64 * (j))
+#define XB_XGEN(j)  (2304 + 64 * (j))
+#define XB_TOP      3328
+#define XB_TOPGEN   3392
+#define XCD_BAR_WORDS 3456
+#define XB_SPIN_CAP (1u << 18)
+
+__device__ __forceinline__ unsigned xb_ld(unsigned* p)              { return __hip_atomic_load(p, __ATOMIC_RELAXED, __HIP_MEMORY_SCOPE_AGENT); }
+__device__ __forceinline__ unsigned xb_add(unsigned* p, unsigned v) { return __hip_atomic_fetch_add(p, v, __ATOMIC_RELAXED, __HIP_MEMORY_SCOPE_AGENT); }
+__device__ __forceinline__ unsigned xb_xcc_id() { return (unsigned)__builtin_amdgcn_s_getreg((3 << 11) | 20) & 0xFu; }
+#define XB_SPIN(cond, bar) do { unsigned _sp = 0; while (cond) { __builtin_amdgcn_s_sleep(1); \
+    if ((++_sp & 255u) == 0u) { if (xb_ld(&(bar)[XB_TMO])) break; if (_sp > XB_SPIN_CAP) { atomicAdd(&(bar)[XB_TMO], 1u); break; } } } } while (0)
+
+struct XcdBarrier {
+    unsigned* bar; unsigned x;
+    volatile LAS unsigned* st;
+};
+
+__device__ __forceinline__ XcdBarrier xcd_barrier_post(unsigned* bar, volatile LAS unsigned* st) {
+    XcdBarrier b; b.bar = bar; b.x = xb_xcc_id(); b.st = st;
+    if (threadIdx.x == 0) (void)xb_add(&bar[XB_XCNT(b.x)], 1u);
+    return b;
+}
+__device__ __forceinline__ void xcd_barrier_complete(unsigned* bar, unsigned x, unsigned& nloc, unsigned& nx) {
+    const unsigned G = gridDim.x * gridDim.y * gridDim.z;
+    unsigned sum, cnt, mine, sp = 0u;
+    for (;;) {
+        sum = 0u; cnt = 0u; mine = 0u;
+#pragma unroll
+        for (unsigned j = 0; j < 16; ++j) { const unsigned c = xb_ld(&bar[XB_XCNT(j)]); sum += c; cnt += (c > 0u) ? 1u : 0u; mine = (j == x) ? c : mine; }
+        if (sum == G) break;
+        __builtin_amdgcn_s_sleep(1);
+        if ((++sp & 255u) == 0u) { if (xb_ld(&bar[XB_TMO])) break; if (sp > XB_SPIN_CAP) { atomicAdd(&bar[XB_TMO], 1u); break; } }
+    }
+    nloc = mine > 0u ? mine : 1u; nx = cnt > 0u ? cnt : 1u;
+}
+
+__device__ __forceinline__ void xcd_barrier(const XcdBarrier& b) {
+    asm volatile("s_waitcnt vmcnt(0)" ::: "memory");
+    __syncthreads();
+    if (threadIdx.x == 0) {
+        unsigned* bar = b.bar;
+        __builtin_amdgcn_s_waitcnt(0);
+        unsigned nloc = b.st[0], nx = b.st[1];
+        if (nloc == 0u) { xcd_barrier_complete(bar, b.x, nloc, nx); b.st[0] = nloc; b.st[1] = nx; }
+        const unsigned old = xb_add(&bar[XB_XSUB(b.x)], 1u);
+        const unsigned gen = old / nloc;
+        if (old + 1u == (gen + 1u) * nloc) {
+            __builtin_amdgcn_fence(__ATOMIC_RELEASE, "agent");
+            asm volatile("s_waitcnt vmcnt(0)" ::: "memory");
+            const unsigned og = xb_add(&bar[XB_TOP], 1u);
+            const unsigned tg = og / nx;
+            if (og + 1u == (tg + 1u) * nx) xb_add(&bar[XB_TOPGEN], 1u);
+            else XB_SPIN(xb_ld(&bar[XB_TOPGEN]) == tg, bar);
+            __builtin_amdgcn_fence(__ATOMIC_ACQUIRE, "agent");
+            xb_add(&bar[XB_XGEN(b.x)], 1u);
+            asm volatile("s_waitcnt vmcnt(0)" ::: "memory");
+        } else {
+            XB_SPIN(xb_ld(&bar[XB_XGEN(b.x)]) == gen, bar);
+            __builtin_amdgcn_fence(__ATOMIC_ACQUIRE, "agent");
+            asm volatile("s_waitcnt vmcnt(0)" ::: "memory");
+        }
+    }
+    __syncthreads();
+}
+
 constexpr int NPHASE = 11;
 __global__ void __launch_bounds__(NWAVES * 64, 2) mega_fwd(Args a) {
     extern __shared__ __attribute__((aligned(16))) unsigned char lds_raw[];
     LAS unsigned char* lds = (LAS unsigned char*)lds_raw;
     cg::grid_group grid = cg::this_grid();
-    const int tid = threadIdx.x, lane = tid & 63, wave = __builtin_amdgcn_readfirstlane(tid >> 6);
     const int G = gridDim.x, bx = blockIdx.x;
     const int vcu = (G % 8 == 0) ? (bx % 8) * (G / 8) + bx / 8 : bx;
-    const int gw = vcu * NWAVES + wave, NGW = G * NWAVES;
+    const int NGW = G * NWAVES;
+#define IDS() int tid_ = threadIdx.x; asm volatile("" : "+v"(tid_)); const int lane = tid_ & 63, wave = __builtin_amdgcn_readfirstlane(tid_ >> 6), gw = vcu * NWAVES + wave; (void)lane; (void)gw
     unsigned char* ws = a.ws;
-    bf16* W1T = (bf16*)(ws + WS_W1T); bf16* WUQT = (bf16*)(ws + WS_WUQT); bf16* WUKVT = (bf16*)(ws + WS_WUKVT); bf16* WOT = (bf16*)(ws + WS_WOT);
-    bf16* W5T = (bf16*)(ws + WS_W5T); bf16* WO2T = (bf16*)(ws + WS_WO2T);
-    float* tab = (float*)(ws + WS_TAB); const float* cosA = tab; const float* sinA = tab + 2048 * 16; const float* cosB = tab + 2048 * 32; const float* sinB = tab + 2048 * 64;
-    float* kmean = (float*)(ws + WS_KMEAN); float* ssq = (float*)(ws + WS_SSQ); bf16* KROPE = (bf16*)(ws + WS_KROPE);
-    bf16* XB = (bf16*)(ws + WS_XB); bf16* CQ = (bf16*)(ws + WS_CQ); bf16* CKV = (bf16*)(ws + WS_CKV); bf16* GATE = (bf16*)(ws + WS_GATE);
-    bf16* QB = (bf16*)(ws + WS_Q); bf16* KB = (bf16*)(ws + WS_K); bf16* VB = (bf16*)(ws + WS_V);
+#define W1T ((bf16*)(ws + WS_W1T))
+#define WUQT ((bf16*)(ws + WS_WUQT))
+#define WUKVT ((bf16*)(ws + WS_WUKVT))
+#define WOT ((bf16*)(ws + WS_WOT))
+#define W5T ((bf16*)(ws + WS_W5T))
+#define WO2T ((bf16*)(ws + WS_WO2T))
+#define cosA ((const float*)(ws + WS_TAB))
+#define sinA ((const float*)(ws + WS_TAB) + 2048 * 16)
+#define cosB ((const float*)(ws + WS_TAB) + 2048 * 32)
+#define sinB ((const float*)(ws + WS_TAB) + 2048 * 64)
+#define kmean ((float*)(ws + WS_KMEAN))
+#define ssq ((float*)(ws + WS_SSQ))
+#define KROPE ((bf16*)(ws + WS_KROPE))
+#define XB ((bf16*)(ws + WS_XB))
+#define CQ ((bf16*)(ws + WS_CQ))
+#define CKV ((bf16*)(ws + WS_CKV))
+#define GATE ((bf16*)(ws + WS_GATE))
+#define QB ((bf16*)(ws + WS_Q))
+#define KB ((bf16*)(ws + WS_K))
+#define VB ((bf16*)(ws + WS_V))
     const int lo = a.ph_lo, hi = a.ph_hi;
 #define IN(k) (lo <= (k) && (k) < hi)
-#define SEAM(k) do { if (IN(k) && IN((k) + 1)) grid.sync(); } while (0)
-
-    if (IN(0)) prep_phase(a, lds, gw, NGW, wave, lane);
+    if (threadIdx.x < 2) ((volatile LAS unsigned*)(lds + LDS_BARST))[threadIdx.x] = 0u;
+    __syncthreads();
+    const XcdBarrier bar = xcd_barrier_post((unsigned*)(ws + WS_BAR), (volatile LAS unsigned*)(lds + LDS_BARST));
+    if (lo < 0) grid.sync();
+#define SEAM(k) do { if (IN(k) && IN((k) + 1)) xcd_barrier(bar); } while (0)
+
+    if (IN(0)) { IDS(); prep_phase(a, lds, gw, NGW, wave, lane); }
     SEAM(0);
     if (IN(1)) {
         pg8::Gemm g{XB, W1T, MT, 2304, 1024}; pg8::StaticOrder S; S.init(MT, 2304, G, bx);
@@ -614,17 +765,17 @@
     }
     SEAM(2);
     if (IN(3)) {
-        for (int bh = vcu; bh < NB * NHEAD; bh += G)
-            for (int qb = 7; qb >= 0; --qb) attn_unit<96, false>(lds, bh >> 4, bh & 15, qb, QB, 1536, KB, KROPE, VB, GATE, nullptr);
+        for (int U = vcu; U < 2048; U += G) { const int v = U & 255, k = U >> 8, xg = v >> 3, j = v & 7, bh = (xg >> 2) * 32 + 4 * k + (xg & 3);
+            attn_unit_checked<96, false>(lds, bh >> 4, bh & 15, (j + k) & 7, QB, 1536, KB, KROPE, VB, GATE, CQ, nullptr); }
     }
     SEAM(3);
     if (IN(4)) {
-        pg8::Gemm g{GATE, WOT, MT, 1024, 1024}; pg8::StaticOrder S; S.init(MT, 1024, G, bx);
+        pg8::Gemm g{CQ, WOT, MT, 1024, 1024}; pg8::StaticOrder S; S.init(MT, 1024, G, bx);
         pg8::Epi4 E{a.in[0], a.out, ALPHA};
         pg8::gemm_phase<pg8::Epi4, pg8::StaticOrder, true, true>(lds, g, S, E);
     }
     SEAM(4);
-    if (IN(5)) ln_phase(a.out, a.out, XB, a.in[10], a.in[11], gw, NGW, lane);
+    if (IN(5)) { IDS(); ln_phase(a.out, a.out, XB, a.in[10], a.in[11], gw, NGW, lane); }
     SEAM(5);
     if (IN(6)) {
         pg8::Gemm g{XB, W5T, MT, 4096, 1024}; pg8::StaticOrder S; S.init(MT, 4096, G, bx);
@@ -632,20 +783,20 @@
         pg8::gemm_phase<pg8::Epi5, pg8::StaticOrder, true, true>(lds, g, S, E);
     }
     SEAM(6);
-    if (IN(7)) kmean_phase(KB, kmean, gw, NGW, lane);
+    if (IN(7)) { IDS(); kmean_phase(KB, kmean, gw, NGW, lane); }
     SEAM(7);
     if (IN(8)) {
-        for (int bh = vcu; bh < NB * NHEAD; bh += G)
-            for (int qb = 7; qb >= 0; --qb) attn_unit<64, true>(lds, bh >> 4, bh & 15, qb, QB, 1024, KB, nullptr, VB, GATE, kmean);
+        for (int U = vcu; U < 2048; U += G) { const int v = U & 255, k = U >> 8, xg = v >> 3, j = v & 7, bh = (xg >> 2) * 32 + 4 * k + (xg & 3);
+            attn_unit_checked<64, true>(lds, bh >> 4, bh & 15, (j + k) & 7, QB, 1024, KB, nullptr, VB, GATE, XB, kmean); }
     }
     SEAM(8);
     if (IN(9)) {
-        pg8::Gemm g{GATE, WO2T, MT, 1024, 1024}; pg8::StaticOrder S; S.init(MT, 1024, G, bx);
+        pg8::Gemm g{XB, WO2T, MT, 1024, 1024}; pg8::StaticOrder S; S.init(MT, 1024, G, bx);
         pg8::Epi4 E{a.out, a.out, ALPHA};
         pg8::gemm_phase<pg8::Epi4, pg8::StaticOrder, true, true>(lds, g, S, E);
     }
     SEAM(9);
-    if (IN(10)) ln_phase(a.out, a.out, nullptr, a.in[10] + 1024, a.in[11] + 1024, gw, NGW, lane);
+    if (IN(10)) { IDS(); ln_phase(a.out, a.out, nullptr, a.in[10] + 1024, a.in[11] + 1024, gw, NGW, lane); }
 #undef IN
 #undef SEAM
 }
@@ -658,13 +809,14 @@
     if (grid == 0) {
         if (n_in != 12 || out_size != MT * DMODEL || ws_size < WS_END) { fprintf(stderr, "kernel_launch: unexpected shapes (n_in %d out %d ws %zu)\n", n_in, out_size, ws_size); grid = -1; return; }
         int dev = 0, cus = 0, per_cu = 0;
-        hipGetDevice(&dev); hipDeviceGetAttribute(&cus, hipDeviceAttributeMultiprocessorCount, dev);
+        (void)hipGetDevice(&dev); (void)hipDeviceGetAttribute(&cus, hipDeviceAttributeMultiprocessorCount, dev);
         if (hipFuncSetAttribute((const void*)mega_fwd, hipFuncAttributeMaxDynamicSharedMemorySize, LDS_BYTES) != hipSuccess) { fprintf(stderr, "hipFuncSetAttribute failed\n"); grid = -1; return; }
         if (hipOccupancyMaxActiveBlocksPerMultiprocessor(&per_cu, (const void*)mega_fwd, NWAVES * 64, LDS_BYTES) != hipSuccess || per_cu < 1) { fprintf(stderr, "occupancy query: %d\n", per_cu); per_cu = 1; }
         (void)hipGetLastError();
         grid = cus;
     }
     if (grid < 0) return;
+    if (hipMemsetAsync((char*)d_ws + WS_BAR, 0, BAR_BYTES, stream) != hipSuccess) { fprintf(stderr, "kernel_launch: memset of the barrier words failed\n"); return; }
     Args a{};
     for (int i = 0; i < 12; ++i) a.in[i] = (const float*)d_in[i];
     a.out = (float*)d_out; a.ws = (unsigned char*)d_ws;
@@ -675,5 +827,8 @@
     void* args[] = {&a};
     hipError_t e = hipLaunchCooperativeKernel((const void*)mega_fwd, dim3(grid), dim3(NWAVES * 64), args, LDS_BYTES, stream);
     if (e != hipSuccess) fprintf(stderr, "cooperative launch failed: %s (grid %d)\n", hipGetErrorString(e), grid);
+#ifdef PROBE_RERUN
+    { const int pr[] = {PROBE_RERUN}; for (int p : pr) { a.ph_lo = p; a.ph_hi = p + 1; hipLaunchKernelGGL(mega_fwd, dim3(grid), dim3(NWAVES * 64), LDS_BYTES, stream, a); } }
 #endif
-}
+#endif
+}
```

New measurement: 1.540 ms. 1.21x faster.
